# Kernel tuning notes

Measured on AMD Instinct MI355X. Metric: run time of the kernel, lower is better.

## Reference

```python
"""One inference step of a 1-layer hybrid streaming encoder (chunk-causal, CHUNK=64).

Layer: x -> RMSNorm -> ONE combined input projection whose columns are partitioned into
  [MLA q-latent (Q_LORA) | MLA kv-latent (KV_LORA) | MLA decoupled rotary key (ROPE_DIM) | Conformer-conv GLU input (2*CONV_CH)]
  head group A: multi-head latent attention (8 heads, compressed KV latent + shared rotary key),
                block-causal chunk mask
  head group B: Conformer convolution module (GLU -> causal depthwise conv width 31 -> LayerNorm over
                channels -> swish); its final pointwise projection is the shared output projection
  per-group output RMSNorm, concat [MLA 512 | conv 512] -> ONE output projection -> residual add
  -> RMSNorm -> SwiGLU FFN -> residual add; final RMSNorm.

Inputs:
  x_prompt        (BATCH, SEQ, D_MODEL)            first chunks, positions 0..SEQ-1
  x_sample        (DEC_BATCH, DEC_SEQ, D_MODEL)    next frames, positions PAST_LEN..PAST_LEN+DEC_SEQ-1
  cache_kv_latent (DEPTH, DEC_BATCH, PAST_LEN, KV_LORA)  normalised compressed KV latent rows
  cache_k_rope    (DEPTH, DEC_BATCH, PAST_LEN, ROPE_DIM) rotated decoupled rotary key rows
  state_conv      (DEPTH, DEC_BATCH, CONV_W-1, CONV_CH)  last 30 GLU-output rows (depthwise conv input)
  then the weights.
Returns the tuple
  (y_prompt      (BATCH, SEQ, D_MODEL),
   y_sample      (DEC_BATCH, DEC_SEQ, D_MODEL),
   new_kv_prompt (DEPTH, BATCH, SEQ, KV_LORA),
   new_kr_prompt (DEPTH, BATCH, SEQ, ROPE_DIM),
   new_cv_prompt (DEPTH, BATCH, CONV_W-1, CONV_CH),
   new_kv_sample (DEPTH, DEC_BATCH, DEC_SEQ, KV_LORA),
   new_kr_sample (DEPTH, DEC_BATCH, DEC_SEQ, ROPE_DIM),
   new_cv_sample (DEPTH, DEC_BATCH, CONV_W-1, CONV_CH))
"""
import math
import jax, jax.numpy as jnp
from jax import lax

D_MODEL = 1024
BATCH = 8
SEQ = 2048
DEPTH = 1
DEC_BATCH = 16
DEC_SEQ = 16
PAST_LEN = 4096

CHUNK = 64
Q_BLOCK = 128
MIX_WIDTH = D_MODEL
MLA_HEADS = 8
NOPE_DIM = 64
ROPE_DIM = 32
V_DIM = 64
MLA_WIDTH = MLA_HEADS * V_DIM
Q_LORA = 384
KV_LORA = 256
ROPE_THETA = 10000.0
ATTN_SCALE = 1.0 / math.sqrt(NOPE_DIM + ROPE_DIM)
CONV_CH = MIX_WIDTH - MLA_WIDTH
CONV_W = 31
CONV_STATE = CONV_W - 1
D_FF = -(-8 * D_MODEL // (3 * 256)) * 256
IN_WIDTH = Q_LORA + KV_LORA + ROPE_DIM + 2 * CONV_CH
EPS = 1e-6


def rms_norm(x, g):
    xf = x.astype(jnp.float32)
    y = xf * lax.rsqrt(jnp.mean(xf * xf, axis=-1, keepdims=True) + EPS)
    return y.astype(x.dtype) * g


def layer_norm(x, g, b):
    xf = x.astype(jnp.float32)
    mu = jnp.mean(xf, axis=-1, keepdims=True)
    xc = xf - mu
    y = xc * lax.rsqrt(jnp.mean(xc * xc, axis=-1, keepdims=True) + EPS)
    return y.astype(x.dtype) * g + b


def rope_angles(pos):
    inv = 1.0 / (ROPE_THETA ** (jnp.arange(0, ROPE_DIM, 2, dtype=jnp.float32) / ROPE_DIM))
    ang = pos.astype(jnp.float32)[:, None] * inv[None, :]
    return jnp.cos(ang), jnp.sin(ang)


def apply_rope(x, cos, sin):
    xf = x.astype(jnp.float32)
    x1, x2 = xf[..., : ROPE_DIM // 2], xf[..., ROPE_DIM // 2:]
    return jnp.concatenate([x1 * cos - x2 * sin, x2 * cos + x1 * sin], axis=-1).astype(x.dtype)


def latent_attend(q_lat, q_pe, c_kv, k_pe, mask):
    s = (jnp.einsum('bqhc,bkc->bhqk', q_lat, c_kv)
         + jnp.einsum('bqhr,bkr->bhqk', q_pe, k_pe)).astype(jnp.float32) * ATTN_SCALE
    if mask is not None:
        s = jnp.where(mask, s, -1e30)
    p = jax.nn.softmax(s, axis=-1).astype(c_kv.dtype)
    return jnp.einsum('bhqk,bkc->bqhc', p, c_kv)


def token_mixers(hn, pos, ckv_past, kpe_past, conv_past,
                 w_in, g_q, w_uq, g_kv, w_uk, w_uv, w_dw, b_dw, g_cn, b_cn, g_om, g_oc, w_out):
    B, S, _ = hn.shape
    proj = hn @ w_in
    cq, ckv, kpe, conv_in = jnp.split(
        proj, [Q_LORA, Q_LORA + KV_LORA, Q_LORA + KV_LORA + ROPE_DIM], axis=-1)
    cos, sin = rope_angles(pos)
    q = (rms_norm(cq, g_q) @ w_uq).reshape(B, S, MLA_HEADS, NOPE_DIM + ROPE_DIM)
    q_nope, q_pe = q[..., :NOPE_DIM], q[..., NOPE_DIM:]
    q_pe = apply_rope(q_pe, cos[:, None, :], sin[:, None, :])
    q_lat = jnp.einsum('bshd,chd->bshc', q_nope, w_uk)
    ckv = rms_norm(ckv, g_kv)
    kpe = apply_rope(kpe, cos, sin)
    a, gate = jnp.split(conv_in, 2, axis=-1)
    u = a * jax.nn.sigmoid(gate)
    if ckv_past is None:
        nb = S // Q_BLOCK
        k_chunk = jnp.arange(S) // CHUNK

        def block(args):
            qi, ql, qp = args
            q_chunk = (qi * Q_BLOCK + jnp.arange(Q_BLOCK)) // CHUNK
            mask = k_chunk[None, :] <= q_chunk[:, None]
            return latent_attend(ql, qp, ckv, kpe, mask)

        qlb = q_lat.reshape(B, nb, Q_BLOCK, MLA_HEADS, KV_LORA).swapaxes(0, 1)
        qpb = q_pe.reshape(B, nb, Q_BLOCK, MLA_HEADS, ROPE_DIM).swapaxes(0, 1)
        o_lat = lax.map(block, (jnp.arange(nb), qlb, qpb))
        o_lat = o_lat.swapaxes(0, 1).reshape(B, S, MLA_HEADS, KV_LORA)
        conv_full = jnp.pad(u, ((0, 0), (CONV_STATE, 0), (0, 0)))
    else:
        keys_c = jnp.concatenate([ckv_past, ckv], axis=1)
        keys_r = jnp.concatenate([kpe_past, kpe], axis=1)
        o_lat = latent_attend(q_lat, q_pe, keys_c, keys_r, None)
        conv_full = jnp.concatenate([conv_past, u], axis=1)
    o_mla = jnp.einsum('bshc,chd->bshd', o_lat, w_uv).reshape(B, S, MLA_WIDTH)
    dw = lax.conv_general_dilated(conv_full, w_dw[:, None, :], (1,), 'VALID',
                                  dimension_numbers=('NWC', 'WIO', 'NWC'),
                                  feature_group_count=CONV_CH) + b_dw
    conv_out = jax.nn.silu(layer_norm(dw, g_cn, b_cn))
    mixed = jnp.concatenate([rms_norm(o_mla, g_om), rms_norm(conv_out, g_oc)], axis=-1) @ w_out
    new_conv = conv_full[:, -CONV_STATE:]
    return mixed, ckv, kpe, new_conv


def encoder_layer(x, pos, ckv_past, kpe_past, conv_past, ln_mix, ln_ffn, w_gate, w_up, w_down, mix_params):
    mixed, ckv, kpe, new_conv = token_mixers(rms_norm(x, ln_mix), pos, ckv_past, kpe_past, conv_past, *mix_params)
    h = x + mixed
    f = rms_norm(h, ln_ffn)
    h = h + (jax.nn.silu(f @ w_gate) * (f @ w_up)) @ w_down
    return h, ckv, kpe, new_conv


def setup_inputs(seed: int = 0) -> dict:
    key = jax.random.key(seed)
    ks = jax.random.split(key, 32)
    n = lambda k, shape, s: jax.random.normal(k, shape, jnp.float32) * s
    gain = lambda k, shape: 1.0 + 0.05 * jax.random.normal(k, shape, jnp.float32)
    return {
        "x_prompt": n(ks[0], (BATCH, SEQ, D_MODEL), 1.0),
        "x_sample": n(ks[1], (DEC_BATCH, DEC_SEQ, D_MODEL), 1.0),
        "cache_kv_latent": n(ks[2], (DEPTH, DEC_BATCH, PAST_LEN, KV_LORA), 1.0),
        "cache_k_rope": n(ks[3], (DEPTH, DEC_BATCH, PAST_LEN, ROPE_DIM), 1.0),
        "state_conv": n(ks[4], (DEPTH, DEC_BATCH, CONV_STATE, CONV_CH), 0.5),
        "ln_mix": gain(ks[5], (DEPTH, D_MODEL)),
        "w_in": n(ks[6], (DEPTH, D_MODEL, IN_WIDTH), D_MODEL ** -0.5),
        "g_q": gain(ks[7], (DEPTH, Q_LORA)),
        "w_uq": n(ks[8], (DEPTH, Q_LORA, MLA_HEADS * (NOPE_DIM + ROPE_DIM)), Q_LORA ** -0.5),
        "g_kv": gain(ks[9], (DEPTH, KV_LORA)),
        "w_uk": n(ks[10], (DEPTH, KV_LORA, MLA_HEADS, NOPE_DIM), KV_LORA ** -0.5),
        "w_uv": n(ks[11], (DEPTH, KV_LORA, MLA_HEADS, V_DIM), KV_LORA ** -0.5),
        "w_dw": n(ks[12], (DEPTH, CONV_W, CONV_CH), CONV_W ** -0.5),
        "b_dw": n(ks[13], (DEPTH, CONV_CH), 0.02),
        "g_cn": gain(ks[14], (DEPTH, CONV_CH)),
        "b_cn": n(ks[15], (DEPTH, CONV_CH), 0.02),
        "g_om": gain(ks[16], (DEPTH, MLA_WIDTH)),
        "g_oc": gain(ks[17], (DEPTH, CONV_CH)),
        "w_out": n(ks[18], (DEPTH, MIX_WIDTH, D_MODEL), MIX_WIDTH ** -0.5),
        "ln_ffn": gain(ks[19], (DEPTH, D_MODEL)),
        "w_gate": n(ks[20], (DEPTH, D_MODEL, D_FF), D_MODEL ** -0.5),
        "w_up": n(ks[21], (DEPTH, D_MODEL, D_FF), D_MODEL ** -0.5),
        "w_down": n(ks[22], (DEPTH, D_FF, D_MODEL), D_FF ** -0.5),
        "g_final": gain(ks[23], (D_MODEL,)),
    }


def reference(x_prompt, x_sample, cache_kv_latent, cache_k_rope, state_conv,
              ln_mix, w_in, g_q, w_uq, g_kv, w_uk, w_uv, w_dw, b_dw, g_cn, b_cn, g_om, g_oc,
              w_out, ln_ffn, w_gate, w_up, w_down, g_final):
    past_len = cache_kv_latent.shape[2]
    pos_p = jnp.arange(x_prompt.shape[1])
    pos_s = past_len + jnp.arange(x_sample.shape[1])
    hp, hs = x_prompt, x_sample
    kv_p, kr_p, cv_p, kv_s, kr_s, cv_s = [], [], [], [], [], []
    for l in range(DEPTH):
        mix_params = (w_in[l], g_q[l], w_uq[l], g_kv[l], w_uk[l], w_uv[l], w_dw[l], b_dw[l],
                      g_cn[l], b_cn[l], g_om[l], g_oc[l], w_out[l])
        hp, a, b, c = encoder_layer(hp, pos_p, None, None, None, ln_mix[l], ln_ffn[l],
                                    w_gate[l], w_up[l], w_down[l], mix_params)
        kv_p.append(a); kr_p.append(b); cv_p.append(c)
        hs, a, b, c = encoder_layer(hs, pos_s, cache_kv_latent[l], cache_k_rope[l], state_conv[l],
                                    ln_mix[l], ln_ffn[l], w_gate[l], w_up[l], w_down[l], mix_params)
        kv_s.append(a); kr_s.append(b); cv_s.append(c)
    y_prompt = rms_norm(hp, g_final)
    y_sample = rms_norm(hs, g_final)
    return (y_prompt, y_sample,
            jnp.stack(kv_p), jnp.stack(kr_p), jnp.stack(cv_p),
            jnp.stack(kv_s), jnp.stack(kr_s), jnp.stack(cv_s))
```

## Files before the change

kernel.hip:

```cpp
#include <hip/hip_runtime.h>
#include <hip/hip_bf16.h>
#include <cstdio>
#include <cstdint>
#include <cmath>
#define LAS __attribute__((address_space(3)))
#define GAS __attribute__((address_space(1)))

constexpr int DM = 1024, NBATCH = 8, SEQ = 2048, SBATCH = 16, SSEQ = 16, PAST = 4096;
constexpr int TP = NBATCH * SEQ, TS = SBATCH * SSEQ, T = TP + TS;
constexpr int QL = 384, KVL = 256, RD = 32, CC = 512, INW = 1696, NH = 8, DFF = 2816, CW = 31, CST = 30;
constexpr int N1 = 1792, NQ = 768, NKV = 1024, NGU = 2 * DFF;
constexpr float EPS = 1e-6f;
constexpr float QSCALE = 0.10206207261596575f * 1.4426950408889634f;
constexpr int NPOS = SEQ + SSEQ;
constexpr size_t O_Y = 0, O_KVP = (size_t)T * DM, O_KRP = O_KVP + (size_t)TP * KVL, O_CVP = O_KRP + (size_t)TP * RD,
                 O_KVS = O_CVP + (size_t)NBATCH * CST * CC, O_KRS = O_KVS + (size_t)TS * KVL, O_CVS = O_KRS + (size_t)TS * RD, O_END = O_CVS + (size_t)SBATCH * CST * CC;
__device__ __forceinline__ int posidx(int row) { return row < TP ? (row & (SEQ - 1)) : SEQ + ((row - TP) & (SSEQ - 1)); }

namespace pg8 {
#define PG8_LAS __attribute__((address_space(3)))
typedef unsigned short bf16_t;
typedef short bf16x8 __attribute__((ext_vector_type(8)));
typedef float f32x4 __attribute__((ext_vector_type(4)));
typedef unsigned u32x4 __attribute__((ext_vector_type(4)));
constexpr int BM = 256, BK = 64, HALF = 128, HTB = HALF * BK * 2  , STAGE_BYTES = 8 * HTB, NXCD = 8, WGM = 8;

__host__ __device__ __forceinline__ int lds_byte(int r, int c) { const int st = (r >> 4) * 2 + (c >> 5), rr = r & 15, cc = c & 31, ob = rr * 64 + cc * 2; return st * 1024 + (ob ^ (((ob >> 9) & 1) << 5)); }
__host__ __device__ __forceinline__ void stage_rc(int b, int& R, int& C) { const int st = b / 1024, sb = b % 1024, swz = sb ^ (((sb >> 9) & 1) << 5); R = (st >> 1) * 16 + swz / 64; C = (st & 1) * 32 + (swz % 64) / 2; }
__host__ __device__ __forceinline__ int perm32(int rho) { const int n = rho >> 4, i = rho & 15; return 8 * (i >> 2) + 4 * n + (i & 3); }

struct Unit { int pm, pn, kt0, nt, kind; };
struct Gemm { const bf16_t* A; const bf16_t* Bt; int M, N, K; };

struct StaticOrder {
    int nM, nN, nwg, G, c;
    __host__ __device__ void init(int M, int N, int G_, int c_) { nM = M / BM; nN = N / BM; nwg = nM * nN; G = G_; c = c_; }
    __host__ __device__ bool next(int i, Unit& u) const {
        const long L = (long)i * G + c; if (L >= nwg) return false;
        int wgid = (int)L; { const int q = nwg / NXCD, r = nwg % NXCD, xcd = wgid % NXCD, off = wgid / NXCD; wgid = (xcd < r ? xcd * (q + 1) : r * (q + 1) + (xcd - r) * q) + off; }
        const int nig = WGM * nN, gid = wgid / nig, fm = gid * WGM, gsz = (nM - fm) < WGM ? (nM - fm) : WGM;
        u.pm = fm + ((wgid % nig) % gsz); u.pn = (wgid % nig) / gsz; u.kt0 = 0; u.nt = 0; u.kind = 0; return true;
    }
    __device__ __forceinline__ void a_ready(const Unit&) const {}
    __device__ __forceinline__ void done(const Unit&) const {}
};


__device__ __forceinline__ unsigned cvt_pk_bf16(float lo, float hi) { unsigned r; asm volatile("v_cvt_pk_bf16_f32 %0, %1, %2" : "=v"(r) : "v"(lo), "v"(hi)); return r; }
__device__ __forceinline__ u32x4 pack8(f32x4 a, f32x4 b) { u32x4 w; w.x = cvt_pk_bf16(a[0], a[1]); w.y = cvt_pk_bf16(a[2], a[3]); w.z = cvt_pk_bf16(b[0], b[1]); w.w = cvt_pk_bf16(b[2], b[3]); return w; }
__device__ __forceinline__ float sq4(f32x4 v) { return (v[0] * v[0] + v[1] * v[1]) + (v[2] * v[2] + v[3] * v[3]); }
__device__ __forceinline__ float sigm(float x) { return __builtin_amdgcn_rcpf(1.f + __builtin_amdgcn_exp2f(-1.4426950408889634f * x)); }
__device__ __forceinline__ f32x4 sigm4(f32x4 x) { return (f32x4){sigm(x[0]), sigm(x[1]), sigm(x[2]), sigm(x[3])}; }
__device__ __forceinline__ void rope4(const float* tab, f32x4& x1, f32x4& x2) {
    const f32x4 t0 = *(const f32x4*)tab, t1 = *(const f32x4*)(tab + 4);
    const f32x4 c = {t0[0], t0[2], t1[0], t1[2]}, s = {t0[1], t0[3], t1[1], t1[3]};
    const f32x4 y1 = x1 * c - x2 * s, y2 = x2 * c + x1 * s; x1 = y1; x2 = y2;
}

struct EpiBf16 {
    static constexpr bool PERM = true, AFTER_DRAIN = false, HAS_INIT = false;
    bf16_t* O; int ldc; int split_cols; size_t split_stride;
    __device__ __forceinline__ void operator()(const f32x4 (&acc)[2][2][4][2], const Unit& u, int wr, int wc, int fr, int fq) const {
        const int row0 = u.pm * BM + wr * 64 + fr; int colt = u.pn * BM; bf16_t* base = O;
        if (split_cols) { const int t = colt / split_cols; base += (size_t)t * split_stride; colt -= t * split_cols; }
        const int col0 = colt + wc * 32 + 8 * fq;
#pragma unroll
        for (int ai = 0; ai < 2; ++ai)
#pragma unroll
            for (int m = 0; m < 4; ++m) { bf16_t* rowp = base + (size_t)(row0 + ai * HALF + m * 16) * ldc + col0;
#pragma unroll
                for (int bj = 0; bj < 2; ++bj) *(u32x4*)(rowp + bj * HALF) = pack8(acc[ai][bj][m][0], acc[ai][bj][m][1]); }
    }
};

struct EpiProj {
    static constexpr bool PERM = true, AFTER_DRAIN = false, HAS_INIT = false;
    bf16_t *CKVN, *CQ, *KPE, *U; float* out; float* ssq_q; const float* g_kv; const float* rope; PG8_LAS float* ex;
    __device__ __forceinline__ void operator()(const f32x4 (&acc)[2][2][4][2], const Unit& u, int wr, int wc, int fr, int fq) const {
        const bool smp = (u.pm == TP / BM);
        const int rl0 = wr * 64 + fr;
        if (u.pn == 0) {
#pragma unroll
            for (int ai = 0; ai < 2; ++ai)
#pragma unroll
                for (int m = 0; m < 4; ++m) { float s = 0.f;
#pragma unroll
                    for (int bj = 0; bj < 2; ++bj) s += sq4(acc[ai][bj][m][0]) + sq4(acc[ai][bj][m][1]);
                    s += __shfl_xor(s, 16); s += __shfl_xor(s, 32);
                    if (fq == 0) ex[(ai * HALF + rl0 + m * 16) * 4 + wc] = s; }
            asm volatile("s_waitcnt lgkmcnt(0)" ::: "memory"); __builtin_amdgcn_s_barrier(); asm volatile("" ::: "memory");
            const int c0 = wc * 32 + 8 * fq;
            f32x4 g[2][2];
#pragma unroll
            for (int bj = 0; bj < 2; ++bj)
#pragma unroll
                for (int n = 0; n < 2; ++n) g[bj][n] = *(const f32x4*)(g_kv + c0 + bj * HALF + 4 * n);
            float* okv = smp ? out + O_KVS : out + O_KVP + (size_t)u.pm * BM * KVL;
#pragma unroll
            for (int ai = 0; ai < 2; ++ai)
#pragma unroll
                for (int m = 0; m < 4; ++m) { const int rl = ai * HALF + rl0 + m * 16; const f32x4 e = *(const PG8_LAS f32x4*)(ex + rl * 4);
                    const float r = rsqrtf(((e[0] + e[1]) + (e[2] + e[3])) * (1.0f / KVL) + EPS);
                    float* of = okv + (size_t)rl * KVL + c0; bf16_t* ob = CKVN + ((size_t)u.pm * BM + rl) * KVL + c0;
#pragma unroll
                    for (int bj = 0; bj < 2; ++bj) { const f32x4 v0 = acc[ai][bj][m][0] * r * g[bj][0], v1 = acc[ai][bj][m][1] * r * g[bj][1];
                        *(f32x4*)(of + bj * HALF) = v0; *(f32x4*)(of + bj * HALF + 4) = v1; *(u32x4*)(ob + bj * HALF) = pack8(v0, v1); } }
        } else if (u.pn <= 2) {
            const int nbj = (u.pn == 1) ? 2 : 1;
            const int cq0 = (u.pn - 1) * BM + wc * 32 + 8 * fq;
#pragma unroll
            for (int ai = 0; ai < 2; ++ai)
#pragma unroll
                for (int m = 0; m < 4; ++m) { const size_t row = (size_t)u.pm * BM + ai * HALF + rl0 + m * 16; float s = 0.f;
#pragma unroll
                    for (int bj = 0; bj < 2; ++bj) if (bj < nbj) { const f32x4 v0 = acc[ai][bj][m][0], v1 = acc[ai][bj][m][1]; s += sq4(v0) + sq4(v1);
                        *(u32x4*)(CQ + row * QL + cq0 + bj * HALF) = pack8(v0, v1); }
                    s += __shfl_xor(s, 16); s += __shfl_xor(s, 32);
                    if (fq == 0) atomicAdd(ssq_q + row, s);
                    if (u.pn == 2 && wc == 0) { f32x4 x1 = acc[ai][1][m][0], x2 = acc[ai][1][m][1];
                        rope4(rope + ((size_t)posidx((int)row) * 16 + 4 * fq) * 2, x1, x2);
                        float* okr = smp ? out + O_KRS + (row - TP) * RD : out + O_KRP + row * RD;
                        *(f32x4*)(okr + 4 * fq) = x1; *(f32x4*)(okr + 16 + 4 * fq) = x2; *(u32x4*)(KPE + row * RD + 8 * fq) = pack8(x1, x2); } }
        } else {
            const int cu = (u.pn - 3) * HALF + wc * 32 + 8 * fq;
            const bool cvp = !smp && ((u.pm & 7) == 7);
#pragma unroll
            for (int ai = 0; ai < 2; ++ai)
#pragma unroll
                for (int m = 0; m < 4; ++m) { const int rl = ai * HALF + rl0 + m * 16; const size_t row = (size_t)u.pm * BM + rl;
                    const f32x4 u0 = acc[ai][0][m][0] * sigm4(acc[ai][1][m][0]), u1 = acc[ai][0][m][1] * sigm4(acc[ai][1][m][1]);
                    *(u32x4*)(U + row * CC + cu) = pack8(u0, u1);
                    if (smp) { const int r = rl, b = r >> 4, s = r & 15; float* o = out + O_CVS + ((size_t)b * CST + (CST - SSEQ) + s) * CC + cu; *(f32x4*)o = u0; *(f32x4*)(o + 4) = u1; }
                    else if (cvp && rl >= BM - CST) { float* o = out + O_CVP + ((size_t)(u.pm >> 3) * CST + (rl - (BM - CST))) * CC + cu; *(f32x4*)o = u0; *(f32x4*)(o + 4) = u1; } }
        }
    }
};

struct EpiQ {
    static constexpr bool PERM = true, AFTER_DRAIN = false, HAS_INIT = false;
    bf16_t* Q; const float* ssq_q; const float* rope;
    __device__ __forceinline__ void operator()(const f32x4 (&acc)[2][2][4][2], const Unit& u, int wr, int wc, int fr, int fq) const {
        float rr[2][4];
#pragma unroll
        for (int ai = 0; ai < 2; ++ai)
#pragma unroll
            for (int m = 0; m < 4; ++m) rr[ai][m] = ssq_q[(size_t)u.pm * BM + ai * HALF + wr * 64 + m * 16 + fr];
#pragma unroll
        for (int ai = 0; ai < 2; ++ai)
#pragma unroll
            for (int m = 0; m < 4; ++m) { const size_t row = (size_t)u.pm * BM + ai * HALF + wr * 64 + m * 16 + fr;
                const float rq = rsqrtf(rr[ai][m] * (1.0f / QL) + EPS) * QSCALE; const float* tab = rope + (size_t)posidx((int)row) * 32;
#pragma unroll
                for (int bj = 0; bj < 2; ++bj) { const int c0 = u.pn * BM + bj * HALF + wc * 32 + 8 * fq; const int gi = (c0 >> 3) % 12;
                    f32x4 v0 = acc[ai][bj][m][0] * rq, v1 = acc[ai][bj][m][1] * rq;
                    const int g = gi >= 8 ? gi - 8 : 0; f32x4 y1 = v0, y2 = v1; rope4(tab + g * 8, y1, y2);
                    if (gi >= 8) { v0 = y1; v1 = y2; }
                    *(u32x4*)(Q + row * NQ + c0) = pack8(v0, v1); }
                asm volatile("" ::: "memory"); }
    }
};

struct PanelSplitOrder {
    StaticOrder so; int nmini, mt;
    __device__ __forceinline__ void init(int G_, int c_, int K, int mt_, bool minis = true) { so.init(TP, DM, G_, c_); mt = mt_; nmini = minis ? 4 * (K / BK / mt_) : 0; }
    __device__ __forceinline__ bool next(int i, Unit& u) const {
        const long L = (long)i * so.G + so.c;
        if (L < so.nwg) return so.next(i, u);
        const int m = (int)(L - so.nwg); if (m >= nmini) return false;
        u.pm = TP / BM; u.pn = m & 3; u.kt0 = (m >> 2) * mt; u.nt = mt; u.kind = 1; return true;
    }
    __device__ __forceinline__ void a_ready(const Unit&) const {}
    __device__ __forceinline__ void done(const Unit&) const {}
};

struct EpiWo {
    static constexpr bool PERM = true, AFTER_DRAIN = false, HAS_INIT = true;
    const float* xp; bf16_t* HB; float* ssq_h; float* SLAB; int mt; int probe;
    __device__ __forceinline__ void init(f32x4 (&acc)[2][2][4][2], const Unit& u, int wr, int wc, int fr, int fq) const {
        const int cb = u.pn * BM + wc * 32 + 8 * fq;
        if (u.kind == 0) {
#pragma unroll
            for (int ai = 0; ai < 2; ++ai)
#pragma unroll
                for (int m = 0; m < 4; ++m) { const float* xr = xp + ((size_t)u.pm * BM + ai * HALF + wr * 64 + m * 16 + fr) * DM + cb;
#pragma unroll
                    for (int bj = 0; bj < 2; ++bj)
#pragma unroll
                        for (int n = 0; n < 2; ++n) acc[ai][bj][m][n] = *(const f32x4*)(xr + bj * HALF + 4 * n); }
        } else {
#pragma unroll
            for (int ai = 0; ai < 2; ++ai)
#pragma unroll
                for (int m = 0; m < 4; ++m)
#pragma unroll
                    for (int bj = 0; bj < 2; ++bj)
#pragma unroll
                        for (int n = 0; n < 2; ++n) acc[ai][bj][m][n] = (f32x4){0.f, 0.f, 0.f, 0.f};
        }
    }
    __device__ __forceinline__ void operator()(const f32x4 (&acc)[2][2][4][2], const Unit& u, int wr, int wc, int fr, int fq) const {
        const int cb = u.pn * BM + wc * 32 + 8 * fq;
        if (probe == 2) {
#pragma unroll
            for (int ai = 0; ai < 2; ++ai)
#pragma unroll
                for (int bj = 0; bj < 2; ++bj)
#pragma unroll
                    for (int m = 0; m < 4; ++m) asm volatile("" :: "v"(acc[ai][bj][m][0]), "v"(acc[ai][bj][m][1]));
            return; }
        if (u.kind == 0) {
#pragma unroll
            for (int ai = 0; ai < 2; ++ai)
#pragma unroll
                for (int m = 0; m < 4; ++m) { const size_t row = (size_t)u.pm * BM + ai * HALF + wr * 64 + m * 16 + fr; float s = 0.f;
#pragma unroll
                    for (int bj = 0; bj < 2; ++bj) { *(u32x4*)(HB + row * DM + cb + bj * HALF) = pack8(acc[ai][bj][m][0], acc[ai][bj][m][1]); s += sq4(acc[ai][bj][m][0]) + sq4(acc[ai][bj][m][1]); }
                    s += __shfl_xor(s, 16); s += __shfl_xor(s, 32);
                    if (fq == 0) atomicAdd(ssq_h + row, s); }
        } else { const int sl = u.kt0 / mt;
#pragma unroll
            for (int ai = 0; ai < 2; ++ai)
#pragma unroll
                for (int m = 0; m < 4; ++m) { const int rl = ai * HALF + wr * 64 + m * 16 + fr;
#pragma unroll
                    for (int bj = 0; bj < 2; ++bj) { float* sp = SLAB + ((size_t)sl * BM + rl) * DM + cb + bj * HALF; *(f32x4*)sp = acc[ai][bj][m][0]; *(f32x4*)(sp + 4) = acc[ai][bj][m][1]; } }
        }
    }
};

struct EpiGU {
    static constexpr bool PERM = true, AFTER_DRAIN = false, HAS_INIT = false;
    bf16_t* ACT; const float* ssq_h;
    __device__ __forceinline__ void operator()(const f32x4 (&acc)[2][2][4][2], const Unit& u, int wr, int wc, int fr, int fq) const {
        const int c0 = u.pn * HALF + wc * 32 + 8 * fq;
        float rr[2][4];
#pragma unroll
        for (int ai = 0; ai < 2; ++ai)
#pragma unroll
            for (int m = 0; m < 4; ++m) rr[ai][m] = ssq_h[(size_t)u.pm * BM + ai * HALF + wr * 64 + m * 16 + fr];
#pragma unroll
        for (int ai = 0; ai < 2; ++ai)
#pragma unroll
            for (int m = 0; m < 4; ++m) { const size_t row = (size_t)u.pm * BM + ai * HALF + wr * 64 + m * 16 + fr;
                const float r = rsqrtf(rr[ai][m] * (1.0f / DM) + EPS);
                const f32x4 g0 = acc[ai][0][m][0] * r, g1 = acc[ai][0][m][1] * r, u0 = acc[ai][1][m][0] * r, u1 = acc[ai][1][m][1] * r;
                *(u32x4*)(ACT + row * DFF + c0) = pack8(g0 * sigm4(g0) * u0, g1 * sigm4(g1) * u1); }
    }
};

struct EpiDown {
    static constexpr bool PERM = true, AFTER_DRAIN = false, HAS_INIT = true;
    bf16_t* H2; const bf16_t* HB; float* SLAB; int mt;
    __device__ __forceinline__ void init(f32x4 (&acc)[2][2][4][2], const Unit& u, int wr, int wc, int fr, int fq) const {
        const int cb = u.pn * BM + wc * 32 + 8 * fq;
        if (u.kind == 0) {
#pragma unroll
            for (int ai = 0; ai < 2; ++ai)
#pragma unroll
                for (int m = 0; m < 4; ++m) { const bf16_t* p = HB + ((size_t)u.pm * BM + ai * HALF + wr * 64 + m * 16 + fr) * DM + cb;
#pragma unroll
                    for (int bj = 0; bj < 2; ++bj) { const u32x4 h = *(const u32x4*)(p + bj * HALF);
                        acc[ai][bj][m][0] = (f32x4){__uint_as_float(h.x << 16), __uint_as_float(h.x & 0xffff0000u), __uint_as_float(h.y << 16), __uint_as_float(h.y & 0xffff0000u)};
                        acc[ai][bj][m][1] = (f32x4){__uint_as_float(h.z << 16), __uint_as_float(h.z & 0xffff0000u), __uint_as_float(h.w << 16), __uint_as_float(h.w & 0xffff0000u)}; } }
        } else {
#pragma unroll
            for (int ai = 0; ai < 2; ++ai)
#pragma unroll
                for (int m = 0; m < 4; ++m)
#pragma unroll
                    for (int bj = 0; bj < 2; ++bj)
#pragma unroll
                        for (int n = 0; n < 2; ++n) acc[ai][bj][m][n] = (f32x4){0.f, 0.f, 0.f, 0.f};
        }
    }
    __device__ __forceinline__ void operator()(const f32x4 (&acc)[2][2][4][2], const Unit& u, int wr, int wc, int fr, int fq) const {
        const int sl = u.kt0 / mt; const int cb = u.pn * BM + wc * 32 + 8 * fq;
        if (u.kind == 0) {
#pragma unroll
            for (int ai = 0; ai < 2; ++ai)
#pragma unroll
                for (int m = 0; m < 4; ++m) { bf16_t* p = H2 + ((size_t)u.pm * BM + ai * HALF + wr * 64 + m * 16 + fr) * DM + cb;
#pragma unroll
                    for (int bj = 0; bj < 2; ++bj) *(u32x4*)(p + bj * HALF) = pack8(acc[ai][bj][m][0], acc[ai][bj][m][1]); }
        } else {
#pragma unroll
            for (int ai = 0; ai < 2; ++ai)
#pragma unroll
                for (int m = 0; m < 4; ++m) { const int rl = ai * HALF + wr * 64 + m * 16 + fr;
#pragma unroll
                    for (int bj = 0; bj < 2; ++bj) { float* p = SLAB + ((size_t)sl * BM + rl) * DM + cb + bj * HALF; *(f32x4*)p = acc[ai][bj][m][0]; *(f32x4*)(p + 4) = acc[ai][bj][m][1]; } }
        }
    }
};

template <class Epi, class Sched, bool ALIGN_EPI = false, bool SP2 = false>
__device__ __forceinline__ void gemm_phase(PG8_LAS unsigned char* lds, const Gemm g, const Sched& S, const Epi& E) {
    int tid_ = threadIdx.x; asm volatile("" : "+v"(tid_));
    const int tid = tid_, wid = __builtin_amdgcn_readfirstlane(tid >> 6), lane = tid & 63, wr = wid >> 2, wc = wid & 3, fr = lane & 15, fq = lane >> 4;
    int K_ = g.K; asm volatile("" : "+s"(K_));
    const int K = K_, nt = K / BK;
    unsigned voffA[2], voffB[2];
#pragma unroll
    for (int i = 0; i < 2; ++i) { int R, C; stage_rc(tid * 16 + i * 8192, R, C); const int Rb = Epi::PERM ? ((R & ~31) + perm32(R & 31)) : R;
        voffA[i] = (unsigned)(R * K + C) * 2u; voffB[i] = (unsigned)(Rb * K + C) * 2u; }
    const size_t kstep = (size_t)(BK * 2);
    const size_t hstep = (size_t)HALF * K * 2;
    const size_t tstep = 2 * hstep;
    const unsigned ldsw = (unsigned)wid * 1024u;
    const int aoff = lds_byte(wr * 64 + fr, fq * 8), boff = lds_byte(wc * 32 + fr, fq * 8);
#define PG8_SA(b, h) (((b) * 2 + (h)) * HTB)
#define PG8_SB(b, h) ((4 + (b) * 2 + (h)) * HTB)
#define PG8_STAGE(bufoff, gbase, voff) do { _Pragma("unroll") for (int _i = 0; _i < 2; ++_i) \
        __builtin_amdgcn_global_load_lds((const unsigned*)((const char*)(gbase) + (voff)[_i]), (PG8_LAS unsigned*)(lds + (bufoff) + ldsw + _i * 8192), 16, 0, 0); } while (0)
#define PG8_LDA(dst, b, h) do { _Pragma("unroll") for (int m = 0; m < 4; ++m) _Pragma("unroll") for (int k = 0; k < 2; ++k) dst[m][k] = *(const PG8_LAS bf16x8*)(lds + PG8_SA(b, h) + aoff + m * 2048 + k * 1024); } while (0)
#define PG8_LDB(dst, b, h) do { _Pragma("unroll") for (int n = 0; n < 2; ++n) _Pragma("unroll") for (int k = 0; k < 2; ++k) dst[n][k] = *(const PG8_LAS bf16x8*)(lds + PG8_SB(b, h) + boff + n * 2048 + k * 1024); } while (0)
#define PG8_MMA(ai, bj, At, Bt) do { __builtin_amdgcn_s_setprio(1); _Pragma("unroll") for (int m = 0; m < 4; ++m) _Pragma("unroll") for (int n = 0; n < 2; ++n) _Pragma("unroll") for (int k = 0; k < 2; ++k) \
        acc[ai][bj][m][n] = __builtin_amdgcn_mfma_f32_16x16x32_bf16(Bt[n][k], At[m][k], acc[ai][bj][m][n], 0, 0, 0); __builtin_amdgcn_s_setprio(0); } while (0)
#define PG8_WAIT_V(n) asm volatile("s_waitcnt vmcnt(" #n ")" ::: "memory")
#define PG8_WAIT_L(n) asm volatile("s_waitcnt lgkmcnt(" #n ")" ::: "memory")
#define PG8_BAR __builtin_amdgcn_s_barrier()
#define PG8_SCHED __builtin_amdgcn_sched_barrier(0)
    Unit cur, nxt; int ui = 0;
    if (!S.next(0, cur)) return;
    f32x4 acc[2][2][4][2];
#define PG8_ACC_INIT(u) do { if constexpr (Epi::HAS_INIT) { int t3 = tid; asm volatile("" : "+v"(t3)); E.init(acc, (u), wr, wc, t3 & 15, (t3 >> 4) & 3); } else { \
        _Pragma("unroll") for (int a = 0; a < 2; ++a) _Pragma("unroll") for (int b = 0; b < 2; ++b) _Pragma("unroll") for (int m = 0; m < 4; ++m) _Pragma("unroll") for (int n = 0; n < 2; ++n) acc[a][b][m][n] = (f32x4){0.f, 0.f, 0.f, 0.f}; } } while (0)
    PG8_ACC_INIT(cur);
    bf16x8 At[4][2], B0[2][2], B1[2][2];
#define PG8_UA(u) ((const char*)g.A + (size_t)(u).pm * tstep + (size_t)(u).kt0 * kstep)
#define PG8_UB(u) ((const char*)g.Bt + (size_t)(u).pn * tstep + (size_t)(u).kt0 * kstep)
    const char* cA = PG8_UA(cur); const char* cB = PG8_UB(cur);
    S.a_ready(cur);
    if constexpr (SP2) {
        PG8_STAGE(PG8_SB(0, 0), cB, voffB); PG8_STAGE(PG8_SB(0, 1), cB + hstep, voffB); PG8_STAGE(PG8_SA(0, 0), cA, voffA); PG8_STAGE(PG8_SA(0, 1), cA + hstep, voffA);
        if (wr == 1) PG8_BAR;
        PG8_WAIT_V(2); PG8_BAR;
        PG8_STAGE(PG8_SB(1, 0), cB + kstep, voffB); PG8_STAGE(PG8_SA(1, 0), cA + kstep, voffA); PG8_STAGE(PG8_SB(1, 1), cB + hstep + kstep, voffB);
        PG8_WAIT_V(6); PG8_BAR;
    } else {
        PG8_STAGE(PG8_SB(0, 0), cB, voffB); PG8_STAGE(PG8_SA(0, 0), cA, voffA); PG8_STAGE(PG8_SB(0, 1), cB + hstep, voffB); PG8_STAGE(PG8_SA(0, 1), cA + hstep, voffA);
        if (wr == 1) PG8_BAR;
        PG8_WAIT_V(4); PG8_BAR;
        PG8_STAGE(PG8_SB(1, 0), cB + kstep, voffB); PG8_STAGE(PG8_SA(1, 0), cA + kstep, voffA); PG8_STAGE(PG8_SB(1, 1), cB + hstep + kstep, voffB);
        PG8_WAIT_V(6); PG8_BAR;
    }
    for (;;) {
        const bool has_next = S.next(ui + 1, nxt);
        const char* nA = has_next ? PG8_UA(nxt) : cA; const char* nB = has_next ? PG8_UB(nxt) : cB;
        const int unt = cur.nt ? cur.nt : nt;
        for (int t = 0; t < unt; t += 2) {
            const bool last = (t == unt - 2);
            const char* a1 = cA + (size_t)(t + 1) * kstep;
            const char* a2 = last ? nA : cA + (size_t)(t + 2) * kstep; const char* b2 = last ? nB : cB + (size_t)(t + 2) * kstep;
            const char* a3 = a2 + kstep; const char* b3 = b2 + kstep;
            if (last && has_next) S.a_ready(nxt);
            if constexpr (SP2) {
            PG8_LDB(B0, 0, 0); PG8_LDB(B1, 0, 1); PG8_SCHED; PG8_LDA(At, 0, 0); PG8_STAGE(PG8_SA(1, 1), a1 + hstep, voffA);
            PG8_WAIT_V(8); PG8_WAIT_L(0); PG8_BAR; PG8_MMA(0, 0, At, B0); PG8_MMA(0, 1, At, B1); PG8_BAR; PG8_SCHED;
            PG8_LDA(At, 0, 1); PG8_STAGE(PG8_SB(0, 0), b2, voffB); PG8_STAGE(PG8_SB(0, 1), b2 + hstep, voffB); PG8_STAGE(PG8_SA(0, 0), a2, voffA);
            PG8_WAIT_V(8); PG8_WAIT_L(0); PG8_BAR; PG8_MMA(1, 0, At, B0); PG8_MMA(1, 1, At, B1); PG8_BAR; PG8_SCHED;
            PG8_LDB(B0, 1, 0); PG8_LDB(B1, 1, 1); PG8_SCHED; PG8_LDA(At, 1, 0); PG8_STAGE(PG8_SA(0, 1), a2 + hstep, voffA);
            PG8_WAIT_V(8); PG8_WAIT_L(0); PG8_BAR; PG8_MMA(0, 0, At, B0); PG8_MMA(0, 1, At, B1); PG8_BAR; PG8_SCHED;
            PG8_LDA(At, 1, 1); PG8_STAGE(PG8_SB(1, 0), b3, voffB); PG8_STAGE(PG8_SB(1, 1), b3 + hstep, voffB); PG8_STAGE(PG8_SA(1, 0), a3, voffA);
            PG8_WAIT_V(8); PG8_WAIT_L(0); PG8_BAR; PG8_MMA(1, 0, At, B0); PG8_MMA(1, 1, At, B1); PG8_BAR; PG8_SCHED;
            } else {
            PG8_LDB(B0, 0, 0); PG8_SCHED; PG8_LDA(At, 0, 0); PG8_STAGE(PG8_SA(1, 1), a1 + hstep, voffA);
            PG8_WAIT_L(8); PG8_BAR; PG8_WAIT_L(0); PG8_MMA(0, 0, At, B0); PG8_BAR; PG8_SCHED;
            PG8_LDB(B1, 0, 1); PG8_STAGE(PG8_SB(0, 0), b2, voffB);
            PG8_BAR; PG8_WAIT_L(0); PG8_MMA(0, 1, At, B1); PG8_BAR;
            PG8_LDA(At, 0, 1); PG8_STAGE(PG8_SA(0, 0), a2, voffA);
            PG8_BAR; PG8_WAIT_L(0); PG8_MMA(1, 0, At, B0); PG8_BAR; PG8_SCHED;
            PG8_STAGE(PG8_SB(0, 1), b2 + hstep, voffB);
            PG8_WAIT_V(6); PG8_BAR; PG8_MMA(1, 1, At, B1); PG8_BAR;
            PG8_LDB(B0, 1, 0); PG8_SCHED; PG8_LDA(At, 1, 0); PG8_STAGE(PG8_SA(0, 1), a2 + hstep, voffA);
            PG8_WAIT_L(8); PG8_BAR; PG8_WAIT_L(0); PG8_MMA(0, 0, At, B0); PG8_BAR; PG8_SCHED;
            PG8_LDB(B1, 1, 1); PG8_STAGE(PG8_SB(1, 0), b3, voffB);
            PG8_BAR; PG8_WAIT_L(0); PG8_MMA(0, 1, At, B1); PG8_BAR;
            PG8_LDA(At, 1, 1); PG8_STAGE(PG8_SA(1, 0), a3, voffA);
            PG8_BAR; PG8_WAIT_L(0); PG8_MMA(1, 0, At, B0); PG8_BAR; PG8_SCHED;
            PG8_STAGE(PG8_SB(1, 1), b3 + hstep, voffB);
            PG8_WAIT_V(6); PG8_BAR; PG8_MMA(1, 1, At, B1); PG8_BAR;
            }
        }
        if constexpr (ALIGN_EPI) { if (wr == 0) PG8_BAR; }
        if constexpr (!Epi::AFTER_DRAIN) { int t2 = tid; asm volatile("" : "+v"(t2)); const int fr2 = t2 & 15, fq2 = (t2 >> 4) & 3;
            E(acc, cur, wr, wc, fr2, fq2); S.done(cur); }
        if (!has_next) break;
        PG8_ACC_INIT(nxt);
        cur = nxt; cA = nA; cB = nB; ++ui;
        if constexpr (ALIGN_EPI) { if (wr == 1) PG8_BAR; }
    }
    PG8_WAIT_V(0);
    if constexpr (!ALIGN_EPI) { if (wr == 0) PG8_BAR; }
    PG8_BAR;
    if constexpr (Epi::AFTER_DRAIN) { E.fused(acc, cur, wr, wc, fr, fq, lds, wid, lane); S.done(cur); }
#undef PG8_ACC_INIT
#undef PG8_UA
#undef PG8_UB
#undef PG8_SA
#undef PG8_SB
#undef PG8_STAGE
#undef PG8_LDA
#undef PG8_LDB
#undef PG8_MMA
#undef PG8_WAIT_V
#undef PG8_WAIT_L
#undef PG8_BAR
#undef PG8_SCHED
}
}
namespace att {
using bf16x8 = __attribute__((ext_vector_type(8))) short;
using s16x4 = __attribute__((ext_vector_type(4))) short;
using f32x16 = __attribute__((ext_vector_type(16))) float;
using f32x4 = __attribute__((ext_vector_type(4))) float;
using u32x4 = __attribute__((ext_vector_type(4))) unsigned;
using u32x2 = __attribute__((ext_vector_type(2))) unsigned;
typedef unsigned short bf16;
typedef LAS char* lptr;
typedef short v4i16_t __attribute__((ext_vector_type(4)));
#define SBAR() __builtin_amdgcn_sched_barrier(0)
__device__ __forceinline__ int crow(int r, int hi) { return (r & 3) + 8 * (r >> 2) + 4 * hi; }
__device__ __forceinline__ void glds16(const void* gsrc, unsigned lds_dst) { unsigned keep;
    asm volatile("s_mov_b32 %0, m0\n\ts_mov_b32 m0, %2\n\ts_nop 0\n\tglobal_load_lds_dwordx4 %1, off\n\ts_mov_b32 m0, %0" : "=&s"(keep) : "v"(gsrc), "s"(lds_dst) : "memory"); }
__device__ __forceinline__ float max3f(float a, float b, float c) { float r; asm("v_max3_f32 %0, %1, %2, %3" : "=v"(r) : "v"(a), "v"(b), "v"(c)); return r; }
__device__ __forceinline__ float max2f(float a, float b) { float r; asm("v_max_f32_e32 %0, %1, %2" : "=v"(r) : "v"(a), "v"(b)); return r; }
typedef float f32x2_t __attribute__((ext_vector_type(2))); typedef __bf16 bf16x2_t __attribute__((ext_vector_type(2)));
__device__ __forceinline__ unsigned cvtpk_s(float lo, float hi) { f32x2_t v = {lo, hi}; bf16x2_t b = __builtin_convertvector(v, bf16x2_t); return __builtin_bit_cast(unsigned, b); }
__device__ __forceinline__ unsigned short f2bf(float f) { unsigned u = __builtin_bit_cast(unsigned, f); return (unsigned short)((u + 0x7fffu + ((u >> 16) & 1u)) >> 16); }
__device__ __forceinline__ float wave_sum(float v) {
#pragma unroll
    for (int o = 1; o < 64; o <<= 1) v += __shfl_xor(v, o);
    return v;
}
#define WAIT_ALL_BAR() asm volatile("s_waitcnt vmcnt(0) lgkmcnt(0)\n\ts_barrier" ::: "memory")

constexpr int KSLOT = 12288, VSLOT = 8192;
constexpr int L_K = 0, L_V = 2 * KSLOT, L_WS = L_V + 2 * VSLOT, L_OST = L_WS + 8 * 256, L_END = L_OST + 8 * 4096;

__device__ __forceinline__ void qkt6(f32x16& p0, f32x16& p1, const char* Kslot, const bf16x8* qr, int r32, int hi) {
    const char* kb = Kslot + hi * 1024 + r32 * 16;
    const f32x16 z = f32x16{};
#pragma unroll
    for (int d0 = 0; d0 < 6; ++d0) {
        const bf16x8 b0 = *reinterpret_cast<const bf16x8*>(kb + d0 * 2048);
        const bf16x8 b1 = *reinterpret_cast<const bf16x8*>(kb + d0 * 2048 + 512);
        if (d0 == 0) { p0 = __builtin_amdgcn_mfma_f32_32x32x16_bf16(b0, qr[0], z, 0, 0, 0); p1 = __builtin_amdgcn_mfma_f32_32x32x16_bf16(b1, qr[0], z, 0, 0, 0); }
        else { p0 = __builtin_amdgcn_mfma_f32_32x32x16_bf16(b0, qr[d0], p0, 0, 0, 0); p1 = __builtin_amdgcn_mfma_f32_32x32x16_bf16(b1, qr[d0], p1, 0, 0, 0); } }
}
__device__ __forceinline__ float rowmax(const f32x16& p0, const f32x16& p1) {
    float a = max3f(p0[0], p0[1], p1[0]), b = max3f(p0[2], p0[3], p1[1]); a = max3f(a, p1[2], p1[3]);
#pragma unroll
    for (int r = 4; r < 16; r += 4) { a = max3f(a, p0[r], p0[r + 1]); b = max3f(b, p0[r + 2], p0[r + 3]); a = max3f(a, p1[r], p1[r + 1]); b = max3f(b, p1[r + 2], p1[r + 3]); }
    const float m = max2f(a, b);
    auto rr = __builtin_amdgcn_permlane32_swap(__float_as_uint(m), __float_as_uint(m), false, false);
    return max2f(__uint_as_float(rr[0]), __uint_as_float(rr[1]));
}
__device__ __forceinline__ void pv(f32x16* o, int vb, bf16x8 pa0, bf16x8 pa1, bf16x8 pa2, bf16x8 pa3) {
#pragma unroll
    for (int d0 = 0; d0 < 2; ++d0) { s16x4 lo[4], hi[4];
#pragma unroll
        for (int ks = 0; ks < 4; ++ks) {
            asm volatile("ds_read_b64_tr_b16 %0,%1 offset:%c2" : "=&v"(lo[ks]) : "v"(vb), "i"(d0 * 4096 + ks * 1024) : "memory");
            asm volatile("ds_read_b64_tr_b16 %0,%1 offset:%c2" : "=&v"(hi[ks]) : "v"(vb), "i"(d0 * 4096 + ks * 1024 + 512) : "memory"); }
        asm volatile("s_waitcnt lgkmcnt(0)" ::: "memory"); SBAR();
#define PK(k) (bf16x8){lo[k][0], lo[k][1], lo[k][2], lo[k][3], hi[k][0], hi[k][1], hi[k][2], hi[k][3]}
        o[d0] = __builtin_amdgcn_mfma_f32_32x32x16_bf16(pa0, PK(0), o[d0], 0, 0, 0);
        o[d0] = __builtin_amdgcn_mfma_f32_32x32x16_bf16(pa1, PK(1), o[d0], 0, 0, 0);
        o[d0] = __builtin_amdgcn_mfma_f32_32x32x16_bf16(pa2, PK(2), o[d0], 0, 0, 0);
        o[d0] = __builtin_amdgcn_mfma_f32_32x32x16_bf16(pa3, PK(3), o[d0], 0, 0, 0);
#undef PK
    }
}

__device__ __forceinline__ void prompt_unit(int b, int h, int qb, const bf16* Q, const bf16* __restrict__ KN, const bf16* __restrict__ KPE, const bf16* __restrict__ V, bf16* O, char* shm) {
    int tid_ = threadIdx.x; asm volatile("" : "+v"(tid_)); const int tid = tid_, lane = tid & 63, r32 = lane & 31, hi = lane >> 5; const int wid = __builtin_amdgcn_readfirstlane(tid >> 6);
    const long rowbase = (long)b * SEQ; const int q0 = qb * 256;
    const bf16* Qw = Q + (rowbase + q0 + wid * 32) * NQ + h * 96;
    const unsigned lds0 = (unsigned)(uintptr_t)shm;
    float* wsf = (float*)(shm + L_WS) + wid * 64;
    const bf16* ksrc = KN + (rowbase + lane) * 512 + h * 64 + wid * 8;
    const bf16* psrc = KPE + (rowbase + lane) * RD + (wid & 3) * 8;
    const bf16* vsrc = V + (rowbase + 16 * (wid & 3) + (lane >> 2)) * 512 + h * 64 + (wid >> 2) * 32 + (lane & 3) * 8;
    const unsigned kdst = lds0 + L_K + wid * 1024, pdst = lds0 + L_K + (8 + (wid & 3)) * 1024, vdst = lds0 + L_V + wid * 1024;
#define DMA_KV(t, sl) do { glds16(ksrc + (long)(t) * 64 * 512, (unsigned)__builtin_amdgcn_readfirstlane(kdst + (sl) * KSLOT)); \
        if (wid < 4) glds16(psrc + (long)(t) * 64 * RD, (unsigned)__builtin_amdgcn_readfirstlane(pdst + (sl) * KSLOT)); \
        glds16(vsrc + (long)(t) * 64 * 512, (unsigned)__builtin_amdgcn_readfirstlane(vdst + (sl) * VSLOT)); } while (0)
    const int vb0 = (int)(lds0 + L_V) + ((lane >> 4) & 1) * 32 + (lane & 3) * 8 + (4 * hi + ((lane & 15) >> 2)) * 64;
    const char* Kbase = shm + L_K;
    const int NT = 4 * qb + 4, nvis = 4 * qb + (wid >> 1) + 1;
    DMA_KV(0, 0);
    bf16x8 qr[6];
#pragma unroll
    for (int d0 = 0; d0 < 6; ++d0) qr[d0] = *reinterpret_cast<const bf16x8*>(&Qw[(long)r32 * NQ + d0 * 16 + hi * 8]);
    float m = -1e30f, l = 0.f; f32x16 o[2]; o[0] = f32x16{}; o[1] = f32x16{};
    WAIT_ALL_BAR();
    for (int t = 0; t < NT; ++t) {
        const int cur = t & 1;
        if (t + 1 < NT) DMA_KV(t + 1, cur ^ 1);
        if (t < nvis) {
            f32x16 p0, p1;
            qkt6(p0, p1, Kbase + cur * KSLOT, qr, r32, hi);
            const float rm = rowmax(p0, p1);
            const float mn = __builtin_fmaxf(m, rm); const float f = __builtin_amdgcn_exp2f(m - mn); m = mn;
            float sacc = 0.f;
#pragma unroll
            for (int r = 0; r < 16; ++r) { p0[r] = __builtin_amdgcn_exp2f(p0[r] - mn); p1[r] = __builtin_amdgcn_exp2f(p1[r] - mn); sacc += p0[r] + p1[r]; }
            l = l * f + sacc;
            if (__any(f != 1.0f)) {
                if (hi == 0) wsf[r32] = f;
                asm volatile("s_waitcnt lgkmcnt(0)" ::: "memory");
#pragma unroll
                for (int r = 0; r < 16; ++r) { const float fr_ = wsf[crow(r, hi)]; o[0][r] *= fr_; o[1][r] *= fr_; }
            }
            u32x4 pw0 = {cvtpk_s(p0[0], p0[1]), cvtpk_s(p0[2], p0[3]), cvtpk_s(p0[4], p0[5]), cvtpk_s(p0[6], p0[7])};
            u32x4 pw1 = {cvtpk_s(p0[8], p0[9]), cvtpk_s(p0[10], p0[11]), cvtpk_s(p0[12], p0[13]), cvtpk_s(p0[14], p0[15])};
            u32x4 pw2 = {cvtpk_s(p1[0], p1[1]), cvtpk_s(p1[2], p1[3]), cvtpk_s(p1[4], p1[5]), cvtpk_s(p1[6], p1[7])};
            u32x4 pw3 = {cvtpk_s(p1[8], p1[9]), cvtpk_s(p1[10], p1[11]), cvtpk_s(p1[12], p1[13]), cvtpk_s(p1[14], p1[15])};
            pv(o, vb0 + cur * VSLOT, __builtin_bit_cast(bf16x8, pw0), __builtin_bit_cast(bf16x8, pw1), __builtin_bit_cast(bf16x8, pw2), __builtin_bit_cast(bf16x8, pw3));
        }
        WAIT_ALL_BAR();
    }
    { auto rr = __builtin_amdgcn_permlane32_swap(__float_as_uint(l), __float_as_uint(l), false, false); l = __uint_as_float(rr[0]) + __uint_as_float(rr[1]); }
    if (hi == 0) wsf[32 + r32] = l;
    asm volatile("s_waitcnt lgkmcnt(0)" ::: "memory");
    float rli[16];
#pragma unroll
    for (int r = 0; r < 16; ++r) rli[r] = __builtin_amdgcn_rcpf(wsf[32 + crow(r, hi)]);
    bf16* Ow = O + (rowbase + q0 + wid * 32) * 512 + h * 64;
    { bf16* stg = (bf16*)(shm + L_OST) + wid * 2048;
#pragma unroll
        for (int r = 0; r < 16; ++r) { const int orow = crow(r, hi);
#pragma unroll
            for (int d0 = 0; d0 < 2; ++d0) stg[orow * 64 + d0 * 32 + r32] = f2bf(o[d0][r] * rli[r]); }
        asm volatile("s_waitcnt lgkmcnt(0)" ::: "memory");
#pragma unroll
        for (int i = 0; i < 4; ++i) { const int row = i * 8 + (lane >> 3), ch = lane & 7; const u32x4 v = *(const u32x4*)(stg + row * 64 + ch * 8); *(u32x4*)(Ow + (long)row * 512 + ch * 8) = v; } }
    asm volatile("s_waitcnt lgkmcnt(0)\n\ts_barrier" ::: "memory");
#undef DMA_KV
}

constexpr int DQS = 592, D_QL = 0, D_KT = 128 * DQS, D_END = D_KT + 64 * DQS;
__device__ __forceinline__ void decode_unit(int b, int sp, const bf16* Q, const bf16* __restrict__ WUKn, const float* __restrict__ cache_kv, const float* __restrict__ cache_kr,
                                            const bf16* __restrict__ CKVN, const bf16* __restrict__ KPE, float* PART, float* ML, lptr shm) {
    int tid_ = threadIdx.x; asm volatile("" : "+v"(tid_)); const int tid = tid_, lane = tid & 63, fr = lane & 15, g = lane >> 4; const int w = __builtin_amdgcn_readfirstlane(tid >> 6);
    const lptr QLp = shm + D_QL, KTp = shm + D_KT;
    const float* kc = cache_kv + ((size_t)b * PAST + (size_t)sp * 256) * KVL; const float* kr = cache_kr + ((size_t)b * PAST + (size_t)sp * 256) * RD;
    f32x4 pre[9];
#define DEC_LOAD(t) do { const float* kc_ = kc + (size_t)(t) * 64 * KVL + tid * 4; _Pragma("unroll") for (int i_ = 0; i_ < 8; ++i_) pre[i_] = *(const f32x4*)(kc_ + i_ * 2048); \
        pre[8] = *(const f32x4*)(kr + (size_t)(t) * 64 * RD + tid * 4); } while (0)
#define DEC_STORE() do { _Pragma("unroll") for (int i_ = 0; i_ < 8; ++i_) { u32x2 w_; w_.x = cvtpk_s(pre[i_][0], pre[i_][1]); w_.y = cvtpk_s(pre[i_][2], pre[i_][3]); \
            *(LAS u32x2*)(KTp + ((tid >> 6) + 8 * i_) * DQS + (tid & 63) * 8) = w_; } \
        { const int a_ = tid & 7; u32x2 w_; w_.x = cvtpk_s(pre[8][0], pre[8][1]); w_.y = cvtpk_s(pre[8][2], pre[8][3]); \
            *(LAS u32x2*)(KTp + (tid >> 3) * DQS + 512 + 16 * (a_ & 3) + 8 * (a_ >> 2)) = w_; } } while (0)
    DEC_LOAD(0);
    __syncthreads();
    const bf16* qrow = Q + ((size_t)TP + b * SSEQ + fr) * NQ + w * 96;
    *(LAS u32x4*)(QLp + (16 * w + fr) * DQS + 512 + 16 * g) = *(const u32x4*)(qrow + 64 + 8 * g);
    { const bf16x8 qf0 = *(const bf16x8*)(qrow + 8 * g), qf1 = *(const bf16x8*)(qrow + 32 + 8 * g);
#pragma unroll 4
        for (int cb = 0; cb < 16; ++cb) { const bf16* wr_ = WUKn + (size_t)(16 * cb + fr) * 512 + w * 64 + 8 * g;
            f32x4 a = {0.f, 0.f, 0.f, 0.f};
            a = __builtin_amdgcn_mfma_f32_16x16x32_bf16(*(const bf16x8*)wr_, qf0, a, 0, 0, 0);
            a = __builtin_amdgcn_mfma_f32_16x16x32_bf16(*(const bf16x8*)(wr_ + 32), qf1, a, 0, 0, 0);
            u32x2 w_; w_.x = cvtpk_s(a[0], a[1]); w_.y = cvtpk_s(a[2], a[3]);
            *(LAS u32x2*)(QLp + (16 * w + fr) * DQS + (16 * cb + 4 * g) * 2) = w_; } }
    DEC_STORE();
    __syncthreads();
    const int NT = 4 + (sp == 15 ? 1 : 0);
    float m = -1e30f, l = 0.f; f32x4 o[16];
#pragma unroll
    for (int cb = 0; cb < 16; ++cb) o[cb] = (f32x4){0.f, 0.f, 0.f, 0.f};
    for (int t = 0; t < NT; ++t) {
        if (t + 1 < 4) DEC_LOAD(t + 1);
        f32x4 s[4];
#pragma unroll
        for (int kb = 0; kb < 4; ++kb) s[kb] = (f32x4){0.f, 0.f, 0.f, 0.f};
#pragma unroll
        for (int ds = 0; ds < 9; ++ds) { const bf16x8 qf = *(const LAS bf16x8*)(QLp + (16 * w + fr) * DQS + (32 * ds + 8 * g) * 2);
#pragma unroll
            for (int kb = 0; kb < 4; ++kb) { const bf16x8 kf = *(const LAS bf16x8*)(KTp + (16 * kb + fr) * DQS + (32 * ds + 8 * g) * 2);
                s[kb] = __builtin_amdgcn_mfma_f32_16x16x32_bf16(kf, qf, s[kb], 0, 0, 0); } }
        if (t == 4) { s[1] = (f32x4){-1e30f, -1e30f, -1e30f, -1e30f}; s[2] = s[1]; s[3] = s[1]; }
        float rm = __builtin_fmaxf(__builtin_fmaxf(s[0][0], s[0][1]), __builtin_fmaxf(s[0][2], s[0][3]));
#pragma unroll
        for (int kb = 1; kb < 4; ++kb) rm = __builtin_fmaxf(rm, __builtin_fmaxf(__builtin_fmaxf(s[kb][0], s[kb][1]), __builtin_fmaxf(s[kb][2], s[kb][3])));
        rm = __builtin_fmaxf(rm, __shfl_xor(rm, 16)); rm = __builtin_fmaxf(rm, __shfl_xor(rm, 32));
        const float mn = __builtin_fmaxf(m, rm), f = __builtin_amdgcn_exp2f(m - mn); m = mn;
        float ls = 0.f;
#pragma unroll
        for (int kb = 0; kb < 4; ++kb)
#pragma unroll
            for (int i = 0; i < 4; ++i) { s[kb][i] = __builtin_amdgcn_exp2f(s[kb][i] - mn); ls += s[kb][i]; }
        l = l * f + ls;
#pragma unroll
        for (int cb = 0; cb < 16; ++cb) o[cb] *= f;
        u32x4 pw[2];
#pragma unroll
        for (int s2 = 0; s2 < 2; ++s2) pw[s2] = (u32x4){cvtpk_s(s[2 * s2][0], s[2 * s2][1]), cvtpk_s(s[2 * s2][2], s[2 * s2][3]), cvtpk_s(s[2 * s2 + 1][0], s[2 * s2 + 1][1]), cvtpk_s(s[2 * s2 + 1][2], s[2 * s2 + 1][3])};
#pragma unroll
        for (int cb = 0; cb < 16; ++cb)
#pragma unroll
            for (int s2 = 0; s2 < 2; ++s2) { const lptr va = KTp + (32 * s2 + 4 * g + (fr >> 2)) * DQS + (16 * cb + 4 * (fr & 3)) * 2;
                const s16x4 lo = __builtin_bit_cast(s16x4, __builtin_amdgcn_ds_read_tr16_b64_v4i16((LAS v4i16_t*)va));
                const s16x4 hh = __builtin_bit_cast(s16x4, __builtin_amdgcn_ds_read_tr16_b64_v4i16((LAS v4i16_t*)(va + 16 * DQS)));
                const bf16x8 vf = {lo[0], lo[1], lo[2], lo[3], hh[0], hh[1], hh[2], hh[3]};
                o[cb] = __builtin_amdgcn_mfma_f32_16x16x32_bf16(vf, __builtin_bit_cast(bf16x8, pw[s2]), o[cb], 0, 0, 0); }
        __syncthreads();
        if (t + 1 < NT) {
            if (t + 1 < 4) { DEC_STORE(); }
            else {
                for (int idx = tid; idx < 16 * 36; idx += 512) { const int key = idx / 36, ch = idx - key * 36; const size_t row = (size_t)TP + b * SSEQ + key;
                    const u32x4 v = (ch < 32) ? *(const u32x4*)(CKVN + row * KVL + ch * 8) : *(const u32x4*)(KPE + row * RD + (ch - 32) * 8);
                    *(LAS u32x4*)(KTp + key * DQS + ch * 16) = v; }
                for (int idx = tid; idx < 48 * 37; idx += 512) { const int key = 16 + idx / 37, ch = idx % 37; *(LAS u32x4*)(KTp + key * DQS + ch * 16) = (u32x4){0u, 0u, 0u, 0u}; }
            }
        }
        __syncthreads();
    }
    l += __shfl_xor(l, 16); l += __shfl_xor(l, 32);
    const size_t prow = ((size_t)(b * 16 + sp) * 128 + 16 * w + fr);
#pragma unroll
    for (int cb = 0; cb < 16; ++cb) *(f32x4*)(PART + prow * 256 + 16 * cb + 4 * g) = o[cb];
    if (g == 0) { ML[prow * 2] = m; ML[prow * 2 + 1] = l; }
#undef DEC_LOAD
#undef DEC_STORE
}

__device__ __forceinline__ void combine_item(int b, int tok, const float* PART, const float* ML, const bf16* __restrict__ Wkv_t, bf16* OMLA, lptr shm) {
    int tid_ = threadIdx.x; asm volatile("" : "+v"(tid_)); const int tid = tid_, lane = tid & 63; const int h = __builtin_amdgcn_readfirstlane(tid >> 6);
    LAS float* OL = (LAS float*)shm;
    float mv[16], lv[16], M = -1e30f;
#pragma unroll
    for (int s = 0; s < 16; ++s) { const size_t pr = ((size_t)(b * 16 + s) * 128 + 16 * h + tok); mv[s] = ML[pr * 2]; lv[s] = ML[pr * 2 + 1]; M = __builtin_fmaxf(M, mv[s]); }
    f32x4 acc = {0.f, 0.f, 0.f, 0.f}; float L = 0.f;
#pragma unroll
    for (int s = 0; s < 16; ++s) { const size_t pr = ((size_t)(b * 16 + s) * 128 + 16 * h + tok); const float wgt = __builtin_amdgcn_exp2f(mv[s] - M);
        L += wgt * lv[s]; acc += *(const f32x4*)(PART + pr * 256 + 4 * lane) * wgt; }
    const float rl = 1.0f / L;
    __syncthreads();
    *(LAS f32x4*)(OL + h * 256 + 4 * lane) = acc * rl;
    __syncthreads();
    const bf16* wrow = Wkv_t + (size_t)(512 + h * 64 + lane) * KVL;
    float sum = 0.f;
#pragma unroll 4
    for (int c8 = 0; c8 < 32; ++c8) { const u32x4 wv = *(const u32x4*)(wrow + c8 * 8); const f32x4 o0 = *(const LAS f32x4*)(OL + h * 256 + c8 * 8), o1 = *(const LAS f32x4*)(OL + h * 256 + c8 * 8 + 4);
        sum += o0[0] * __uint_as_float(wv.x << 16) + o0[1] * __uint_as_float(wv.x & 0xffff0000u) + o0[2] * __uint_as_float(wv.y << 16) + o0[3] * __uint_as_float(wv.y & 0xffff0000u)
             + o1[0] * __uint_as_float(wv.z << 16) + o1[1] * __uint_as_float(wv.z & 0xffff0000u) + o1[2] * __uint_as_float(wv.w << 16) + o1[3] * __uint_as_float(wv.w & 0xffff0000u); }
    OMLA[((size_t)TP + b * SSEQ + tok) * 512 + h * 64 + lane] = f2bf(sum);
}

constexpr int M_UH = 0, M_WDW = 62 * 1024, M_END = M_WDW + 31 * 2048;
template <int NR> __device__ __forceinline__ void mix_rows(lptr UH, const LAS float* WDW, int lrow0, size_t grow0, const float* bdw, const float* gcn, const float* bcn,
                                                           const bf16* __restrict__ OMLA, bf16* MIX, int lane) {
    float acc[NR][8];
#pragma unroll
    for (int r = 0; r < NR; ++r)
#pragma unroll
        for (int e = 0; e < 8; ++e) acc[r][e] = bdw[e];
#pragma unroll 4
    for (int j = 0; j < CW; ++j) {
        const f32x4 w0 = *(const LAS f32x4*)(WDW + j * 512 + 8 * lane), w1 = *(const LAS f32x4*)(WDW + j * 512 + 8 * lane + 4);
#pragma unroll
        for (int r = 0; r < NR; ++r) { const u32x4 uv = *(const LAS u32x4*)(UH + (lrow0 + r + j) * 1024 + 16 * lane);
            acc[r][0] += __uint_as_float(uv.x << 16) * w0[0]; acc[r][1] += __uint_as_float(uv.x & 0xffff0000u) * w0[1];
            acc[r][2] += __uint_as_float(uv.y << 16) * w0[2]; acc[r][3] += __uint_as_float(uv.y & 0xffff0000u) * w0[3];
            acc[r][4] += __uint_as_float(uv.z << 16) * w1[0]; acc[r][5] += __uint_as_float(uv.z & 0xffff0000u) * w1[1];
            acc[r][6] += __uint_as_float(uv.w << 16) * w1[2]; acc[r][7] += __uint_as_float(uv.w & 0xffff0000u) * w1[3]; }
    }
#pragma unroll
    for (int r = 0; r < NR; ++r) {
        float s = 0.f;
#pragma unroll
        for (int e = 0; e < 8; ++e) s += acc[r][e];
        const float mu = wave_sum(s) * (1.0f / CC);
        float q = 0.f;
#pragma unroll
        for (int e = 0; e < 8; ++e) { acc[r][e] -= mu; q += acc[r][e] * acc[r][e]; }
        const float rs = rsqrtf(wave_sum(q) * (1.0f / CC) + EPS);
        float q2 = 0.f;
#pragma unroll
        for (int e = 0; e < 8; ++e) { const float ln = acc[r][e] * rs * gcn[e] + bcn[e]; const float co = ln * __builtin_amdgcn_rcpf(1.f + __builtin_amdgcn_exp2f(-1.4426950408889634f * ln)); acc[r][e] = co; q2 += co * co; }
        const float r2 = rsqrtf(wave_sum(q2) * (1.0f / CC) + EPS);
        const size_t row = grow0 + r;
        u32x4 ov; ov.x = cvtpk_s(acc[r][0] * r2, acc[r][1] * r2); ov.y = cvtpk_s(acc[r][2] * r2, acc[r][3] * r2); ov.z = cvtpk_s(acc[r][4] * r2, acc[r][5] * r2); ov.w = cvtpk_s(acc[r][6] * r2, acc[r][7] * r2);
        *(u32x4*)(MIX + row * DM + 512 + 8 * lane) = ov;
        const u32x4 om = *(const u32x4*)(OMLA + row * 512 + 8 * lane);
        float x[8] = {__uint_as_float(om.x << 16), __uint_as_float(om.x & 0xffff0000u), __uint_as_float(om.y << 16), __uint_as_float(om.y & 0xffff0000u),
                      __uint_as_float(om.z << 16), __uint_as_float(om.z & 0xffff0000u), __uint_as_float(om.w << 16), __uint_as_float(om.w & 0xffff0000u)};
        float q3 = 0.f;
#pragma unroll
        for (int e = 0; e < 8; ++e) q3 += x[e] * x[e];
        const float r3 = rsqrtf(wave_sum(q3) * (1.0f / 512.0f) + EPS);
        u32x4 o2; o2.x = cvtpk_s(x[0] * r3, x[1] * r3); o2.y = cvtpk_s(x[2] * r3, x[3] * r3); o2.z = cvtpk_s(x[4] * r3, x[5] * r3); o2.w = cvtpk_s(x[6] * r3, x[7] * r3);
        *(u32x4*)(MIX + row * DM + 8 * lane) = o2;
    }
}
#undef SBAR
}

constexpr int NWAVES = 8;
#ifndef MK_N_LAUNCHES
#define MK_N_LAUNCHES 1
#endif
constexpr int NPHASE = 11;
#ifndef MK_DUP
#define MK_DUP 0
#endif
constexpr int N_LAUNCHES = MK_N_LAUNCHES;

constexpr size_t MiB = 1u << 20;
constexpr size_t WS_CTL = 0, CTL_ZERO_BYTES = 512 * 1024;
constexpr size_t WS_W1 = 1 * MiB, WS_WQ = 5 * MiB, WS_WKV = 6 * MiB, WS_WO = 7 * MiB, WS_WGU = 9 * MiB, WS_WD = 20 * MiB, WS_WUKN = 25 * MiB + 512 * 1024, WS_ROPE = 26 * MiB;
constexpr size_t WS_XN = 27 * MiB, WS_MIX = WS_XN, WS_CQ = 60 * MiB, WS_CKVN = 73 * MiB, WS_KPE = 82 * MiB, WS_U = 84 * MiB, WS_Q = 101 * MiB, WS_ACT = 27 * MiB;
constexpr size_t WS_H2 = 126 * MiB;
constexpr size_t WS_SLAB6 = 208 * MiB, WS_SLAB8 = 212 * MiB;
constexpr int MT6 = 4, MT8 = 4;
constexpr size_t WS_KN = 126 * MiB, WS_V = 142 * MiB, WS_OMLA = 158 * MiB, WS_HB = 175 * MiB, WS_PART = 208 * MiB, WS_ML = 240 * MiB, WS_END = 241 * MiB;
static_assert(WS_W1 + (size_t)N1 * DM * 2 <= WS_WQ && WS_WQ + (size_t)NQ * QL * 2 <= WS_WKV && WS_WKV + (size_t)NKV * KVL * 2 <= WS_WO && WS_WO + (size_t)DM * DM * 2 <= WS_WGU &&
              WS_WGU + (size_t)NGU * DM * 2 <= WS_WD && WS_WD + (size_t)DM * DFF * 2 <= WS_WUKN && WS_WUKN + (size_t)KVL * 512 * 2 <= WS_ROPE && WS_ROPE + (size_t)NPOS * 16 * 8 <= WS_XN, "weight map");
static_assert(WS_XN + (size_t)T * DM * 2 <= WS_CQ && WS_CQ + (size_t)T * QL * 2 <= WS_CKVN && WS_CKVN + (size_t)T * KVL * 2 <= WS_KPE && WS_KPE + (size_t)T * RD * 2 <= WS_U &&
              WS_U + (size_t)T * CC * 2 <= WS_Q && WS_Q + (size_t)T * NQ * 2 <= WS_KN && WS_ACT + (size_t)T * DFF * 2 <= WS_KN && WS_KN + (size_t)TP * 512 * 2 <= WS_V &&
              WS_V + (size_t)TP * 512 * 2 <= WS_OMLA && WS_OMLA + (size_t)T * 512 * 2 <= WS_HB && WS_HB + (size_t)T * DM * 2 <= WS_PART && WS_PART + (size_t)256 * 128 * 256 * 4 <= WS_ML &&
              WS_ML + (size_t)256 * 128 * 2 * 4 <= WS_END, "activation map");
constexpr int CW_TMO = 0, CW_CODE = 1, CW_BAR = 4096, CW_CNT6 = 8192, CW_SSQ_Q = 16384, CW_SSQ_H = CW_SSQ_Q + T;
static_assert((size_t)(CW_SSQ_H + T) * 4 <= CTL_ZERO_BYTES, "CTL words inside the memset region");
constexpr int RING_OFF = 0, RING_BYTES = 131072, EX_OFF = RING_BYTES, LDSCTL_OFF = EX_OFF + 4096, MISC_OFF = LDSCTL_OFF + 320, LDS_BYTES = 147456;
static_assert(MISC_OFF + 128 <= LDS_BYTES && att::L_END <= RING_BYTES && att::D_END <= RING_BYTES && att::M_END <= RING_BYTES, "LDS map");

typedef unsigned short bf16;
typedef unsigned v4u __attribute__((ext_vector_type(4)));
typedef float f32x4 __attribute__((ext_vector_type(4)));
typedef GAS unsigned gu32;
#define RLX_AGENT __ATOMIC_RELAXED, __HIP_MEMORY_SCOPE_AGENT
#define LDS_WAIT() asm volatile("s_waitcnt lgkmcnt(0)" ::: "memory")
#define VM_WAIT() asm volatile("s_waitcnt vmcnt(0)" ::: "memory")
__device__ __forceinline__ unsigned f2bf(float f) { unsigned u = __builtin_bit_cast(unsigned, f); return (u + 0x7fffu + ((u >> 16) & 1u)) >> 16; }
__device__ __forceinline__ unsigned pk2(float lo, float hi) { return f2bf(lo) | (f2bf(hi) << 16); }

#define XB_TMO      128
#define XB_XCNT(j)  (256  + 64 * (j))
#define XB_XSUB(j)  (1280 + 64 * (j))
#define XB_XGEN(j)  (2304 + 64 * (j))
#define XB_TOP      3328
#define XB_TOPGEN   3392
#define XCD_BAR_WORDS 3456
#define XB_SPIN_CAP (1u << 18)

__device__ __forceinline__ unsigned xb_ld(unsigned* p)              { return __hip_atomic_load(p, __ATOMIC_RELAXED, __HIP_MEMORY_SCOPE_AGENT); }
__device__ __forceinline__ unsigned xb_add(unsigned* p, unsigned v) { return __hip_atomic_fetch_add(p, v, __ATOMIC_RELAXED, __HIP_MEMORY_SCOPE_AGENT); }
__device__ __forceinline__ unsigned xb_xcc_id() { return (unsigned)__builtin_amdgcn_s_getreg((3 << 11) | 20) & 0xFu; }
#define XB_SPIN(cond, bar) do { unsigned _sp = 0; while (cond) { __builtin_amdgcn_s_sleep(1); \
    if ((++_sp & 255u) == 0u) { if (xb_ld(&(bar)[XB_TMO])) break; if (_sp > XB_SPIN_CAP) { atomicAdd(&(bar)[XB_TMO], 1u); break; } } } } while (0)

struct XcdBarrier {
    unsigned* bar; unsigned x;
    volatile LAS unsigned* st;
};

__device__ __forceinline__ XcdBarrier xcd_barrier_post(unsigned* bar, volatile LAS unsigned* st) {
    XcdBarrier b; b.bar = bar; b.x = xb_xcc_id(); b.st = st;
    if (threadIdx.x == 0) (void)xb_add(&bar[XB_XCNT(b.x)], 1u);
    return b;
}
__device__ __forceinline__ void xcd_barrier_complete(unsigned* bar, unsigned x, unsigned& nloc, unsigned& nx) {
    const unsigned G = gridDim.x * gridDim.y * gridDim.z;
    unsigned sum, cnt, mine, sp = 0u;
    for (;;) {
        sum = 0u; cnt = 0u; mine = 0u;
#pragma unroll
        for (unsigned j = 0; j < 16; ++j) { const unsigned c = xb_ld(&bar[XB_XCNT(j)]); sum += c; cnt += (c > 0u) ? 1u : 0u; mine = (j == x) ? c : mine; }
        if (sum == G) break;
        __builtin_amdgcn_s_sleep(1);
        if ((++sp & 255u) == 0u) { if (xb_ld(&bar[XB_TMO])) break; if (sp > XB_SPIN_CAP) { atomicAdd(&bar[XB_TMO], 1u); break; } }
    }
    nloc = mine > 0u ? mine : 1u; nx = cnt > 0u ? cnt : 1u;
}

__device__ __forceinline__ void xcd_barrier(const XcdBarrier& b) {
    asm volatile("s_waitcnt vmcnt(0)" ::: "memory");
    __syncthreads();
    if (threadIdx.x == 0) {
        unsigned* bar = b.bar;
        __builtin_amdgcn_s_waitcnt(0);
        unsigned nloc = b.st[0], nx = b.st[1];
        if (nloc == 0u) { xcd_barrier_complete(bar, b.x, nloc, nx); b.st[0] = nloc; b.st[1] = nx; }
        const unsigned old = xb_add(&bar[XB_XSUB(b.x)], 1u);
        const unsigned gen = old / nloc;
        if (old + 1u == (gen + 1u) * nloc) {
            __builtin_amdgcn_fence(__ATOMIC_RELEASE, "agent");
            asm volatile("s_waitcnt vmcnt(0)" ::: "memory");
            const unsigned og = xb_add(&bar[XB_TOP], 1u);
            const unsigned tg = og / nx;
            if (og + 1u == (tg + 1u) * nx) xb_add(&bar[XB_TOPGEN], 1u);
            else XB_SPIN(xb_ld(&bar[XB_TOPGEN]) == tg, bar);
            __builtin_amdgcn_fence(__ATOMIC_ACQUIRE, "agent");
            xb_add(&bar[XB_XGEN(b.x)], 1u);
            asm volatile("s_waitcnt vmcnt(0)" ::: "memory");
        } else {
            XB_SPIN(xb_ld(&bar[XB_XGEN(b.x)]) == gen, bar);
            __builtin_amdgcn_fence(__ATOMIC_ACQUIRE, "agent");
            asm volatile("s_waitcnt vmcnt(0)" ::: "memory");
        }
    }
    __syncthreads();
}


template <class Src> __device__ __forceinline__ void p0_transpose_item(const Src& S, int K, bf16* WT, LAS float* scr, int item, int lane) {
    const int nblk = Src::N / 32, kb = item / nblk, nb = item % nblk, k0 = 64 * kb, n0 = 32 * nb;
#pragma unroll 8
    for (int i = 0; i < 32; ++i) { const int kk = 2 * i + (lane >> 5); scr[kk * 33 + (lane & 31)] = S.load(k0 + kk, n0 + (lane & 31)); }
    LDS_WAIT(); asm volatile("" ::: "memory");
    const int c = lane & 7;
#pragma unroll
    for (int j = 0; j < 4; ++j) { const int n = (lane >> 3) + 8 * j; const LAS float* s = scr + (8 * c) * 33 + n;
        v4u o; o.x = pk2(s[0 * 33], s[1 * 33]); o.y = pk2(s[2 * 33], s[3 * 33]); o.z = pk2(s[4 * 33], s[5 * 33]); o.w = pk2(s[6 * 33], s[7 * 33]);
        *(GAS v4u*)(WT + (size_t)(n0 + n) * K + k0 + 8 * c) = o; }
    LDS_WAIT(); asm volatile("" ::: "memory");
}
struct SrcW1 { static constexpr int N = N1; const float* w;
    __device__ __forceinline__ float load(int k, int n) const { int col;
        if (n < 256) col = QL + n;
        else if (n < 640) col = n - 256;
        else if (n < 672) { const int p = n - 640; col = QL + KVL + ((p >> 2) & 1) * 16 + 4 * (p >> 3) + (p & 3); }
        else if (n < 768) return 0.f;
        else { const int q = (n - 768) & 255, t = (n - 768) >> 8; col = QL + KVL + RD + ((q >> 7) ? CC : 0) + 128 * t + (q & 127); }
        return w[(size_t)k * INW + col]; } };
struct SrcWq { static constexpr int N = NQ; const float* w; const float* g;
    __device__ __forceinline__ float load(int k, int n) const { const int h = n / 96, r = n - h * 96; int col = h * 96 + r;
        if (r >= 64) { const int p = r - 64; col = h * 96 + 64 + ((p >> 2) & 1) * 16 + 4 * (p >> 3) + (p & 3); }
        return w[(size_t)k * NQ + col] * g[k]; } };
struct SrcWkv { static constexpr int N = NKV; const float* w;
    __device__ __forceinline__ float load(int k, int n) const { return w[(size_t)k * 512 + (n & 511)]; } };
struct SrcWo { static constexpr int N = DM; const float* w; const float* g;
    __device__ __forceinline__ float load(int k, int n) const { return w[(size_t)k * DM + n] * g[k & 511]; } };
struct SrcWgu { static constexpr int N = NGU; const float* w; const float* ln;
    __device__ __forceinline__ float load(int k, int n) const { const int t = n >> 8, q = n & 255, j = 128 * t + (q & 127); return w[(size_t)k * DFF + j] * ln[k]; } };
struct SrcWd { static constexpr int N = DM; const float* w;
    __device__ __forceinline__ float load(int k, int n) const { return w[(size_t)k * DM + n]; } };

__device__ __forceinline__ void rms_row(const float* xrow, const float* g, bf16* out_bf, float* out_f32, int lane, const float* slab = nullptr, int nslab = 0, const bf16* hbrow = nullptr) {
    const GAS f32x4* xr = (const GAS f32x4*)xrow + lane; const GAS f32x4* gr = (const GAS f32x4*)g + lane;
    f32x4 v[4]; float s = 0.f;
    if (hbrow) {
#pragma unroll
        for (int j = 0; j < 4; ++j) { const unsigned long long h = ((const GAS unsigned long long*)hbrow + lane)[64 * j]; const unsigned lo = (unsigned)h, hi = (unsigned)(h >> 32);
            v[j] = (f32x4){__uint_as_float(lo << 16), __uint_as_float(lo & 0xffff0000u), __uint_as_float(hi << 16), __uint_as_float(hi & 0xffff0000u)}; }
    } else {
#pragma unroll
        for (int j = 0; j < 4; ++j) v[j] = xr[64 * j];
    }
    if (slab) for (int sl = 0; sl < nslab; ++sl) { const GAS f32x4* sr = (const GAS f32x4*)(slab + (size_t)sl * 256 * DM) + lane;
#pragma unroll
        for (int j = 0; j < 4; ++j) v[j] += sr[64 * j]; }
#pragma unroll
    for (int j = 0; j < 4; ++j) s += (v[j].x * v[j].x + v[j].y * v[j].y) + (v[j].z * v[j].z + v[j].w * v[j].w);
    const float r = rsqrtf(att::wave_sum(s) * (1.0f / DM) + EPS);
#pragma unroll
    for (int j = 0; j < 4; ++j) { const f32x4 o = v[j] * r * gr[64 * j];
        if (out_bf) { GAS unsigned long long* o8 = (GAS unsigned long long*)out_bf + lane; o8[64 * j] = (unsigned long long)pk2(o.x, o.y) | ((unsigned long long)pk2(o.z, o.w) << 32); }
        else ((GAS f32x4*)out_f32 + lane)[64 * j] = o; }
}

struct Args { const float* in[24]; float* out; unsigned char* ws; int ph_lo, ph_hi; };
__global__ void __launch_bounds__(NWAVES * 64, 2) mk_fwd(Args args) {
    extern __shared__ __attribute__((aligned(16))) unsigned char lds[];
    LAS unsigned char* const ldsp = (LAS unsigned char*)lds;
    volatile LAS unsigned* const MISC = (volatile LAS unsigned*)(ldsp + MISC_OFF);
    const int tid0 = threadIdx.x, wave = __builtin_amdgcn_readfirstlane(tid0 >> 6);
#define PHASE_IDS() int tid = tid0; asm volatile("" : "+v"(tid)); const int lane = tid & 63; const int gtid = (int)blockIdx.x * (NWAVES * 64) + tid; (void)lane; (void)gtid
    const int G = gridDim.x; const int vcu = (G % 8 == 0) ? ((int)blockIdx.x % 8) * (G / 8) + (int)blockIdx.x / 8 : (int)blockIdx.x;
    unsigned char* const ws = args.ws; float* const out = args.out;
    gu32* const ctl = (gu32*)(ws + WS_CTL);
    const float *x_p = args.in[0], *x_s = args.in[1], *cache_kv = args.in[2], *cache_kr = args.in[3], *st_conv = args.in[4], *ln_mix = args.in[5], *w_in = args.in[6], *g_q = args.in[7],
                *w_uq = args.in[8], *g_kv = args.in[9], *w_uk = args.in[10], *w_uv = args.in[11], *w_dw = args.in[12], *b_dw = args.in[13], *g_cn = args.in[14], *b_cn = args.in[15],
                *g_om = args.in[16], *g_oc = args.in[17], *w_out = args.in[18], *ln_ffn = args.in[19], *w_gate = args.in[20], *w_up = args.in[21], *w_down = args.in[22], *g_final = args.in[23];
    bf16 *W1t = (bf16*)(ws + WS_W1), *Wq_t = (bf16*)(ws + WS_WQ), *Wkv_t = (bf16*)(ws + WS_WKV), *Wo_t = (bf16*)(ws + WS_WO), *Wgu_t = (bf16*)(ws + WS_WGU), *Wd_t = (bf16*)(ws + WS_WD), *WUKn = (bf16*)(ws + WS_WUKN);
    float* ROPE = (float*)(ws + WS_ROPE);
    bf16 *XN = (bf16*)(ws + WS_XN), *MIX = (bf16*)(ws + WS_MIX), *CQ = (bf16*)(ws + WS_CQ), *CKVN = (bf16*)(ws + WS_CKVN), *KPE = (bf16*)(ws + WS_KPE), *U = (bf16*)(ws + WS_U), *Q = (bf16*)(ws + WS_Q),
         *ACT = (bf16*)(ws + WS_ACT), *KN = (bf16*)(ws + WS_KN), *V = (bf16*)(ws + WS_V), *OMLA = (bf16*)(ws + WS_OMLA), *HB = (bf16*)(ws + WS_HB);
    float *PART = (float*)(ws + WS_PART), *ML = (float*)(ws + WS_ML), *SSQ_Q = (float*)(ws + WS_CTL) + CW_SSQ_Q, *SSQ_H = (float*)(ws + WS_CTL) + CW_SSQ_H, *Y = out + O_Y;

    for (int u = tid0; u < (LDS_BYTES - LDSCTL_OFF) / 4; u += NWAVES * 64) ((LAS unsigned*)(ldsp + LDSCTL_OFF))[u] = 0u;
    __syncthreads();
    XcdBarrier bar; bar.bar = (unsigned*)(ctl + CW_BAR); bar.x = 0; bar.st = nullptr;
    if (N_LAUNCHES != NPHASE) bar = xcd_barrier_post((unsigned*)(ctl + CW_BAR), MISC + 8);
#define GRID_BAR() do { if (N_LAUNCHES == NPHASE) { if (tid0 == 0) __hip_atomic_store(ctl + CW_TMO, 0xBADBA0u, RLX_AGENT); } else { xcd_barrier(bar); } } while (0)
    const int lo = args.ph_lo, hi = args.ph_hi;
#define IN(k) (lo <= (k) && (k) < hi)
#define BOTH(k) (IN(k) && IN((k) + 1))
    const int gw = vcu * NWAVES + wave, NGW = G * NWAVES, NGT = G * NWAVES * 64;

    for (int rep_ = 0; rep_ < 1 + ((MK_DUP >> 0) & 1); ++rep_)
    if (IN(0)) {
        PHASE_IDS();
        LAS float* scr = (LAS float*)(ldsp + RING_OFF + wave * 16384);
        constexpr int I_1 = (DM / 64) * (N1 / 32), I_Q = (QL / 64) * (NQ / 32), I_KV = (KVL / 64) * (NKV / 32), I_O = (DM / 64) * (DM / 32), I_GU = (DM / 64) * (NGU / 32), I_D = (DFF / 64) * (DM / 32);
        constexpr int NITEMS = I_1 + I_Q + I_KV + I_O + I_GU + I_D;
        for (int it = gw; it < NITEMS; it += NGW) {
            int r = it;
            if (r < I_1) { p0_transpose_item(SrcW1{w_in}, DM, W1t, scr, r, lane); continue; } r -= I_1;
            if (r < I_Q) { p0_transpose_item(SrcWq{w_uq, g_q}, QL, Wq_t, scr, r, lane); continue; } r -= I_Q;
            if (r < I_KV) { const bool second = (r % (NKV / 32)) * 32 >= 512; p0_transpose_item(SrcWkv{second ? w_uv : w_uk}, KVL, Wkv_t, scr, r, lane); continue; } r -= I_KV;
            if (r < I_O) { const bool second = (r / (DM / 32)) * 64 >= 512; p0_transpose_item(SrcWo{w_out, second ? g_oc : g_om}, DM, Wo_t, scr, r, lane); continue; } r -= I_O;
            if (r < I_GU) { const bool up = (((r % (NGU / 32)) * 32) & 255) >= 128; p0_transpose_item(SrcWgu{up ? w_up : w_gate, ln_ffn}, DM, Wgu_t, scr, r, lane); continue; } r -= I_GU;
            p0_transpose_item(SrcWd{w_down}, DFF, Wd_t, scr, r, lane);
        }
        for (int m = gw; m < T; m += NGW) rms_row(m < TP ? x_p + (size_t)m * DM : x_s + (size_t)(m - TP) * DM, ln_mix, XN + (size_t)m * DM, nullptr, lane);
        for (int i = gtid; i < NPOS * 16; i += NGT) { const int pi = i >> 4, fi = i & 15; const int pos = pi < SEQ ? pi : PAST + (pi - SEQ);
            const double ang = (double)pos * exp2(-(double)fi * 0.8304820237218406);
            ROPE[2 * i] = (float)cos(ang); ROPE[2 * i + 1] = (float)sin(ang); }
        for (int i = gtid; i < KVL * 512 / 4; i += NGT) { const f32x4 v = *(const f32x4*)(w_uk + (size_t)i * 4); *(unsigned long long*)(WUKn + (size_t)i * 4) = (unsigned long long)pk2(v.x, v.y) | ((unsigned long long)pk2(v.z, v.w) << 32); }
        for (int i = gtid; i < SBATCH * (CST - SSEQ) * CC / 4; i += NGT) { const int c4 = i % (CC / 4), r = (i / (CC / 4)) % (CST - SSEQ), b = i / ((CC / 4) * (CST - SSEQ));
            *(f32x4*)(out + O_CVS + ((size_t)b * CST + r) * CC + c4 * 4) = *(const f32x4*)(st_conv + ((size_t)b * CST + SSEQ + r) * CC + c4 * 4); }
        if (BOTH(0)) GRID_BAR();
        if ((MK_DUP >> 20) & 1) { GRID_BAR(); GRID_BAR(); GRID_BAR(); GRID_BAR(); }
    }
    if (IN(1)) {
        pg8::Gemm g{XN, W1t, T, N1, DM}; pg8::StaticOrder S; S.init(T, N1, G, (int)blockIdx.x);
        if ((MK_DUP >> 1) & 1) { pg8::EpiProj Ed{CKVN, CQ, KPE, U, out, (float*)(ws + WS_ML), g_kv, ROPE, (LAS float*)(ldsp + EX_OFF)};
            pg8::gemm_phase<pg8::EpiProj, pg8::StaticOrder, true, true>(ldsp + RING_OFF, g, S, Ed); GRID_BAR(); }
        pg8::EpiProj E{CKVN, CQ, KPE, U, out, SSQ_Q, g_kv, ROPE, (LAS float*)(ldsp + EX_OFF)};
        pg8::gemm_phase<pg8::EpiProj, pg8::StaticOrder, true, true>(ldsp + RING_OFF, g, S, E);
        if (BOTH(1)) GRID_BAR();
    }
    for (int rep_ = 0; rep_ < 1 + ((MK_DUP >> 2) & 1); ++rep_)
    if (IN(2)) {
        { pg8::Gemm g{CQ, Wq_t, T, NQ, QL}; pg8::StaticOrder S; S.init(T, NQ, G, (int)blockIdx.x);
          pg8::EpiQ E{Q, SSQ_Q, ROPE};
          pg8::gemm_phase<pg8::EpiQ, pg8::StaticOrder, true, true>(ldsp + RING_OFF, g, S, E); }
        { pg8::Gemm g{CKVN, Wkv_t, TP, NKV, KVL}; pg8::StaticOrder S; S.init(TP, NKV, G, (int)blockIdx.x);
          pg8::EpiBf16 E{KN, 512, 512, (size_t)(WS_V - WS_KN) / 2};
          pg8::gemm_phase<pg8::EpiBf16, pg8::StaticOrder, true, true>(ldsp + RING_OFF, g, S, E); }
        if (BOTH(2)) GRID_BAR();
    }
    for (int rep_ = 0; rep_ < 1 + ((MK_DUP >> 3) & 1); ++rep_)
    if (IN(3)) {
        PHASE_IDS();
        for (int p = vcu; p < 256; p += G) { const int bh = p >> 2, s = p & 3;
            att::prompt_unit(bh >> 3, bh & 7, 7 - s, Q, KN, KPE, V, OMLA, (char*)lds + RING_OFF);
            att::prompt_unit(bh >> 3, bh & 7, s, Q, KN, KPE, V, OMLA, (char*)lds + RING_OFF); }
        for (int p = vcu; p < 256; p += G) att::decode_unit(p >> 4, p & 15, Q, WUKn, cache_kv, cache_kr, CKVN, KPE, PART, ML, (att::lptr)(ldsp + RING_OFF));
        if (BOTH(3)) GRID_BAR();
    }
    for (int rep_ = 0; rep_ < 1 + ((MK_DUP >> 4) & 1); ++rep_)
    if (IN(4)) {
        PHASE_IDS();
        for (int p = vcu; p < 256; p += G) att::combine_item(p >> 4, p & 15, PART, ML, Wkv_t, OMLA, (att::lptr)(ldsp + RING_OFF));
        if (BOTH(4)) GRID_BAR();
    }
    for (int rep_ = 0; rep_ < 1 + ((MK_DUP >> 5) & 1); ++rep_)
    if (IN(5)) {
        PHASE_IDS();
        const att::lptr UH = (att::lptr)(ldsp + RING_OFF + att::M_UH); LAS float* WDW = (LAS float*)(ldsp + RING_OFF + att::M_WDW);
        __syncthreads();
        for (int i = tid; i < CW * CC / 4; i += NWAVES * 64) *(LAS f32x4*)(WDW + 4 * i) = *(const f32x4*)(w_dw + 4 * i);
        float bdw[8], gcn[8], bcn[8];
#pragma unroll
        for (int e = 0; e < 8; ++e) { bdw[e] = b_dw[8 * lane + e]; gcn[e] = g_cn[8 * lane + e]; bcn[e] = b_cn[8 * lane + e]; }
        for (int it = vcu; it < 512 + SBATCH; it += G) {
            __syncthreads();
            if (it < 512) { const int r0 = it * 32, b = r0 >> 11, s0 = r0 & (SEQ - 1);
                v4u tmp[8];
#pragma unroll
                for (int k = 0; k < 8; ++k) { const int i = tid + 512 * k, lr = (i >> 6) < 61 ? (i >> 6) : 61, ch = i & 63, s = s0 - CST + lr;
                    const v4u v = *(const v4u*)(U + ((size_t)b * SEQ + (s >= 0 ? s : 0)) * CC + ch * 8); tmp[k] = (s >= 0) ? v : (v4u){0u, 0u, 0u, 0u}; }
#pragma unroll
                for (int k = 0; k < 8; ++k) { const int i = tid + 512 * k; if (i < 62 * 64) *(LAS v4u*)(UH + (i >> 6) * 1024 + (i & 63) * 16) = tmp[k]; }
                __syncthreads();
                att::mix_rows<4>(UH, WDW, wave * 4, (size_t)r0 + wave * 4, bdw, gcn, bcn, OMLA, MIX, lane);
            } else { const int bs = it - 512;
                f32x4 ta[4], tc[4]; v4u tu[2];
#pragma unroll
                for (int k = 0; k < 4; ++k) { const int i = tid + 512 * k, lr = (i >> 6) < CST - 1 ? (i >> 6) : CST - 1, ch = i & 63; const float* sp = st_conv + ((size_t)bs * CST + lr) * CC + ch * 8;
                    ta[k] = *(const f32x4*)sp; tc[k] = *(const f32x4*)(sp + 4); }
#pragma unroll
                for (int k = 0; k < 2; ++k) { const int i = tid + 512 * k; tu[k] = *(const v4u*)(U + ((size_t)TP + bs * SSEQ + (i >> 6)) * CC + (i & 63) * 8); }
#pragma unroll
                for (int k = 0; k < 4; ++k) { const int i = tid + 512 * k; v4u v; v.x = pk2(ta[k].x, ta[k].y); v.y = pk2(ta[k].z, ta[k].w); v.z = pk2(tc[k].x, tc[k].y); v.w = pk2(tc[k].z, tc[k].w);
                    if (i < CST * 64) *(LAS v4u*)(UH + (i >> 6) * 1024 + (i & 63) * 16) = v; }
#pragma unroll
                for (int k = 0; k < 2; ++k) { const int i = tid + 512 * k; *(LAS v4u*)(UH + (CST + (i >> 6)) * 1024 + (i & 63) * 16) = tu[k]; }
                __syncthreads();
                att::mix_rows<2>(UH, WDW, wave * 2, (size_t)TP + bs * SSEQ + wave * 2, bdw, gcn, bcn, OMLA, MIX, lane);
            }
        }
        if (BOTH(5)) GRID_BAR();
    }
    if (IN(6)) {
        pg8::Gemm g{MIX, Wo_t, T, DM, DM}; pg8::PanelSplitOrder S; S.init(G, (int)blockIdx.x, DM, MT6);
        if ((MK_DUP >> 6) & 1) { pg8::PanelSplitOrder Sd; Sd.init(G, (int)blockIdx.x, DM, MT6, ((MK_DUP >> 15) & 1) == 0); pg8::EpiWo Ed{x_p, HB, (float*)(ws + WS_ML), (float*)(ws + WS_SLAB6), MT6, (MK_DUP >> 12) & 7};
            pg8::gemm_phase<pg8::EpiWo, pg8::PanelSplitOrder, true, true>(ldsp + RING_OFF, g, Sd, Ed); GRID_BAR(); }
        pg8::EpiWo E{x_p, HB, SSQ_H, (float*)(ws + WS_SLAB6), MT6, 0};
        pg8::gemm_phase<pg8::EpiWo, pg8::PanelSplitOrder, true, true>(ldsp + RING_OFF, g, S, E);
        if (BOTH(6)) GRID_BAR();
    }
    if (IN(7)) {
        PHASE_IDS();
        for (int r = gw; r < TS; r += NGW) { const GAS f32x4* xr = (const GAS f32x4*)(x_s + (size_t)r * DM) + lane; f32x4 v[4]; float s = 0.f;
#pragma unroll
            for (int j = 0; j < 4; ++j) v[j] = xr[64 * j];
            for (int sl = 0; sl < DM / 64 / MT6; ++sl) { const GAS f32x4* sr = (const GAS f32x4*)((const float*)(ws + WS_SLAB6) + ((size_t)sl * 256 + r) * DM) + lane;
#pragma unroll
                for (int j = 0; j < 4; ++j) v[j] += sr[64 * j]; }
            GAS unsigned long long* o8 = (GAS unsigned long long*)(HB + ((size_t)TP + r) * DM) + lane;
#pragma unroll
            for (int j = 0; j < 4; ++j) { s += (v[j].x * v[j].x + v[j].y * v[j].y) + (v[j].z * v[j].z + v[j].w * v[j].w); o8[64 * j] = (unsigned long long)pk2(v[j].x, v[j].y) | ((unsigned long long)pk2(v[j].z, v[j].w) << 32); }
            s = att::wave_sum(s); if (lane == 0) SSQ_H[TP + r] = s; }
        if (BOTH(7)) GRID_BAR();
    }
    for (int rep_ = 0; rep_ < 1 + ((MK_DUP >> 8) & 1); ++rep_)
    if (IN(8)) {
        pg8::Gemm g{HB, Wgu_t, T, NGU, DM}; pg8::StaticOrder S; S.init(T, NGU, G, (int)blockIdx.x);
        pg8::EpiGU E{ACT, SSQ_H};
        pg8::gemm_phase<pg8::EpiGU, pg8::StaticOrder, true, true>(ldsp + RING_OFF, g, S, E);
        if (BOTH(8)) GRID_BAR();
    }
    if (IN(9)) {
        pg8::Gemm g{ACT, Wd_t, T, DM, DFF}; pg8::PanelSplitOrder S; S.init(G, (int)blockIdx.x, DFF, MT8);
        if ((MK_DUP >> 9) & 1) { pg8::PanelSplitOrder Sd; Sd.init(G, (int)blockIdx.x, DFF, MT8, ((MK_DUP >> 15) & 1) == 0); pg8::EpiDown Ed{(bf16*)(ws + WS_H2), HB, (float*)(ws + WS_SLAB8), MT8};
            pg8::gemm_phase<pg8::EpiDown, pg8::PanelSplitOrder, true, true>(ldsp + RING_OFF, g, Sd, Ed); GRID_BAR(); }
        pg8::EpiDown E{(bf16*)(ws + WS_H2), HB, (float*)(ws + WS_SLAB8), MT8};
        pg8::gemm_phase<pg8::EpiDown, pg8::PanelSplitOrder, true, true>(ldsp + RING_OFF, g, S, E);
        if (BOTH(9)) GRID_BAR();
    }
    if (IN(10)) {
        PHASE_IDS();
        bf16* H2 = (bf16*)(ws + WS_H2);
        if ((MK_DUP >> 10) & 1) { for (int m = gw; m < T; m += NGW) rms_row(nullptr, g_final, nullptr, (float*)(ws + WS_XN) + (size_t)m * DM, lane, m >= TP ? (const float*)(ws + WS_SLAB8) + (size_t)(m - TP) * DM : nullptr, DFF / 64 / MT8, m >= TP ? HB + (size_t)m * DM : H2 + (size_t)m * DM); GRID_BAR(); }
        for (int m = gw; m < T; m += NGW) rms_row(nullptr, g_final, nullptr, Y + (size_t)m * DM, lane, m >= TP ? (const float*)(ws + WS_SLAB8) + (size_t)(m - TP) * DM : nullptr, DFF / 64 / MT8, m >= TP ? HB + (size_t)m * DM : H2 + (size_t)m * DM);
    }
#undef IN
#undef BOTH
}

extern "C" void kernel_launch(void* const* d_in, const int* in_sizes, int n_in, void* d_out, int out_size, void* d_ws, size_t ws_size, hipStream_t stream) {
    static int grid = 0;
    if (grid == 0) {
        if (n_in != 24 || in_sizes[0] != TP * DM || (size_t)out_size != O_END || ws_size < WS_END) { fprintf(stderr, "kernel_launch: shape mismatch (n_in %d, in0 %d, out %d, ws %zu); nothing launched\n", n_in, n_in > 0 ? in_sizes[0] : -1, out_size, ws_size); grid = -1; return; }
        int dev = 0, cus = 0, per_cu = 0;
        if (hipGetDevice(&dev) != hipSuccess || hipDeviceGetAttribute(&cus, hipDeviceAttributeMultiprocessorCount, dev) != hipSuccess) { fprintf(stderr, "kernel_launch: device query failed\n"); grid = -1; return; }
        if (hipFuncSetAttribute((const void*)mk_fwd, hipFuncAttributeMaxDynamicSharedMemorySize, LDS_BYTES) != hipSuccess) { fprintf(stderr, "kernel_launch: hipFuncSetAttribute failed\n"); grid = -1; return; }
        if (hipOccupancyMaxActiveBlocksPerMultiprocessor(&per_cu, (const void*)mk_fwd, NWAVES * 64, LDS_BYTES) != hipSuccess || per_cu < 1) { fprintf(stderr, "kernel_launch: occupancy query says %d workgroups per CU; nothing launched\n", per_cu); (void)hipGetLastError(); grid = -1; return; }
        grid = cus;
    }
    if (grid < 0) return;
    if (hipMemsetAsync((char*)d_ws + WS_CTL, 0, CTL_ZERO_BYTES, stream) != hipSuccess) { fprintf(stderr, "kernel_launch: hipMemsetAsync failed\n"); return; }
    Args a{};
    for (int i = 0; i < 24; ++i) a.in[i] = (const float*)d_in[i];
    a.out = (float*)d_out; a.ws = (unsigned char*)d_ws;
    for (int li = 0; li < N_LAUNCHES; ++li) {
        a.ph_lo = (N_LAUNCHES == NPHASE) ? li : 0; a.ph_hi = (N_LAUNCHES == NPHASE) ? li + 1 : NPHASE;
        hipLaunchKernelGGL(mk_fwd, dim3(grid), dim3(NWAVES * 64), LDS_BYTES, stream, a);
        const hipError_t le = hipPeekAtLastError();
        if (le != hipSuccess) { fprintf(stderr, "kernel_launch: launch %d failed: %s\n", li, hipGetErrorName(le)); break; }
    }
}
```

Before: 724.8 us.

## Fuse decode combine into conv mix, pipeline prompt attention, DPP wave sum

Several changes land together. The decode MLA value up-projection moves into decode_unit as MFMA on the partial outputs, shrinking PART from 256 to 64 floats per row. The separate combine phase and its grid barrier are removed, with the split-softmax combine now done inside the conv mix rows for sample tokens. Prompt attention gets a triple-buffered V slot and a software-pipelined loop for half the waves, so the softmax of tile t-1 overlaps the QK^T of tile t. The conv mix loop is restructured as a register-rotated sliding window, wave_sum uses DPP and permlane swaps instead of shuffles, and debug probe knobs are added to the GU epilogue. These trade extra LDS and register pressure for fewer barriers and less traffic.

```diff
diff --git a/kernel.hip b/kernel.hip
--- a/kernel.hip
+++ b/kernel.hip
@@ -230,8 +230,16 @@
 
 struct EpiGU {
     static constexpr bool PERM = true, AFTER_DRAIN = false, HAS_INIT = false;
-    bf16_t* ACT; const float* ssq_h;
+    bf16_t* ACT; const float* ssq_h; int probe;
     __device__ __forceinline__ void operator()(const f32x4 (&acc)[2][2][4][2], const Unit& u, int wr, int wc, int fr, int fq) const {
+        if (probe == 2) {
+#pragma unroll
+            for (int ai = 0; ai < 2; ++ai)
+#pragma unroll
+                for (int bj = 0; bj < 2; ++bj)
+#pragma unroll
+                    for (int m = 0; m < 4; ++m) asm volatile("" :: "v"(acc[ai][bj][m][0]), "v"(acc[ai][bj][m][1]));
+            return; }
         const int c0 = u.pn * HALF + wc * 32 + 8 * fq;
         float rr[2][4];
 #pragma unroll
@@ -244,7 +252,8 @@
             for (int m = 0; m < 4; ++m) { const size_t row = (size_t)u.pm * BM + ai * HALF + wr * 64 + m * 16 + fr;
                 const float r = rsqrtf(rr[ai][m] * (1.0f / DM) + EPS);
                 const f32x4 g0 = acc[ai][0][m][0] * r, g1 = acc[ai][0][m][1] * r, u0 = acc[ai][1][m][0] * r, u1 = acc[ai][1][m][1] * r;
-                *(u32x4*)(ACT + row * DFF + c0) = pack8(g0 * sigm4(g0) * u0, g1 * sigm4(g1) * u1); }
+                const u32x4 w = pack8(g0 * sigm4(g0) * u0, g1 * sigm4(g1) * u1);
+                if (probe != 3) *(u32x4*)(ACT + row * DFF + c0) = w; else asm volatile("" :: "v"(w)); }
     }
 };
 
@@ -429,14 +438,18 @@
 __device__ __forceinline__ unsigned cvtpk_s(float lo, float hi) { f32x2_t v = {lo, hi}; bf16x2_t b = __builtin_convertvector(v, bf16x2_t); return __builtin_bit_cast(unsigned, b); }
 __device__ __forceinline__ unsigned short f2bf(float f) { unsigned u = __builtin_bit_cast(unsigned, f); return (unsigned short)((u + 0x7fffu + ((u >> 16) & 1u)) >> 16); }
 __device__ __forceinline__ float wave_sum(float v) {
-#pragma unroll
-    for (int o = 1; o < 64; o <<= 1) v += __shfl_xor(v, o);
+    v += __builtin_bit_cast(float, __builtin_amdgcn_update_dpp(0, __builtin_bit_cast(int, v), 0xB1, 0xF, 0xF, true));
+    v += __builtin_bit_cast(float, __builtin_amdgcn_update_dpp(0, __builtin_bit_cast(int, v), 0x4E, 0xF, 0xF, true));
+    v += __builtin_bit_cast(float, __builtin_amdgcn_update_dpp(0, __builtin_bit_cast(int, v), 0x141, 0xF, 0xF, true));
+    v += __builtin_bit_cast(float, __builtin_amdgcn_update_dpp(0, __builtin_bit_cast(int, v), 0x140, 0xF, 0xF, true));
+    { auto r = __builtin_amdgcn_permlane16_swap(__float_as_uint(v), __float_as_uint(v), false, false); v = __uint_as_float(r[0]) + __uint_as_float(r[1]); }
+    { auto r = __builtin_amdgcn_permlane32_swap(__float_as_uint(v), __float_as_uint(v), false, false); v = __uint_as_float(r[0]) + __uint_as_float(r[1]); }
     return v;
 }
 #define WAIT_ALL_BAR() asm volatile("s_waitcnt vmcnt(0) lgkmcnt(0)\n\ts_barrier" ::: "memory")
 
-constexpr int KSLOT = 12288, VSLOT = 8192;
-constexpr int L_K = 0, L_V = 2 * KSLOT, L_WS = L_V + 2 * VSLOT, L_OST = L_WS + 8 * 256, L_END = L_OST + 8 * 4096;
+constexpr int KSLOT = 12288, VSLOT = 8192, NKS = 2, NVS = 3;
+constexpr int L_K = 0, L_V = NKS * KSLOT, L_WS = L_V + NVS * VSLOT, L_OST = L_WS + 8 * 256, L_END = L_OST + 8 * 4096;
 
 __device__ __forceinline__ void qkt6(f32x16& p0, f32x16& p1, const char* Kslot, const bf16x8* qr, int r32, int hi) {
     const char* kb = Kslot + hi * 1024 + r32 * 16;
@@ -483,44 +496,51 @@
     const bf16* psrc = KPE + (rowbase + lane) * RD + (wid & 3) * 8;
     const bf16* vsrc = V + (rowbase + 16 * (wid & 3) + (lane >> 2)) * 512 + h * 64 + (wid >> 2) * 32 + (lane & 3) * 8;
     const unsigned kdst = lds0 + L_K + wid * 1024, pdst = lds0 + L_K + (8 + (wid & 3)) * 1024, vdst = lds0 + L_V + wid * 1024;
-#define DMA_KV(t, sl) do { glds16(ksrc + (long)(t) * 64 * 512, (unsigned)__builtin_amdgcn_readfirstlane(kdst + (sl) * KSLOT)); \
-        if (wid < 4) glds16(psrc + (long)(t) * 64 * RD, (unsigned)__builtin_amdgcn_readfirstlane(pdst + (sl) * KSLOT)); \
-        glds16(vsrc + (long)(t) * 64 * 512, (unsigned)__builtin_amdgcn_readfirstlane(vdst + (sl) * VSLOT)); } while (0)
+#define DMA_KV(t, ks, vs) do { glds16(ksrc + (long)(t) * 64 * 512, (unsigned)__builtin_amdgcn_readfirstlane(kdst + (ks) * KSLOT)); \
+        if (wid < 4) glds16(psrc + (long)(t) * 64 * RD, (unsigned)__builtin_amdgcn_readfirstlane(pdst + (ks) * KSLOT)); \
+        glds16(vsrc + (long)(t) * 64 * 512, (unsigned)__builtin_amdgcn_readfirstlane(vdst + (vs) * VSLOT)); } while (0)
     const int vb0 = (int)(lds0 + L_V) + ((lane >> 4) & 1) * 32 + (lane & 3) * 8 + (4 * hi + ((lane & 15) >> 2)) * 64;
     const char* Kbase = shm + L_K;
     const int NT = 4 * qb + 4, nvis = 4 * qb + (wid >> 1) + 1;
-    DMA_KV(0, 0);
+    DMA_KV(0, 0, 0);
     bf16x8 qr[6];
 #pragma unroll
     for (int d0 = 0; d0 < 6; ++d0) qr[d0] = *reinterpret_cast<const bf16x8*>(&Qw[(long)r32 * NQ + d0 * 16 + hi * 8]);
     float m = -1e30f, l = 0.f; f32x16 o[2]; o[0] = f32x16{}; o[1] = f32x16{};
+    f32x16 p0, p1;
     WAIT_ALL_BAR();
-    for (int t = 0; t < NT; ++t) {
-        const int cur = t & 1;
-        if (t + 1 < NT) DMA_KV(t + 1, cur ^ 1);
-        if (t < nvis) {
-            f32x16 p0, p1;
-            qkt6(p0, p1, Kbase + cur * KSLOT, qr, r32, hi);
-            const float rm = rowmax(p0, p1);
-            const float mn = __builtin_fmaxf(m, rm); const float f = __builtin_amdgcn_exp2f(m - mn); m = mn;
-            float sacc = 0.f;
-#pragma unroll
-            for (int r = 0; r < 16; ++r) { p0[r] = __builtin_amdgcn_exp2f(p0[r] - mn); p1[r] = __builtin_amdgcn_exp2f(p1[r] - mn); sacc += p0[r] + p1[r]; }
-            l = l * f + sacc;
-            if (__any(f != 1.0f)) {
-                if (hi == 0) wsf[r32] = f;
-                asm volatile("s_waitcnt lgkmcnt(0)" ::: "memory");
-#pragma unroll
-                for (int r = 0; r < 16; ++r) { const float fr_ = wsf[crow(r, hi)]; o[0][r] *= fr_; o[1][r] *= fr_; }
-            }
-            u32x4 pw0 = {cvtpk_s(p0[0], p0[1]), cvtpk_s(p0[2], p0[3]), cvtpk_s(p0[4], p0[5]), cvtpk_s(p0[6], p0[7])};
-            u32x4 pw1 = {cvtpk_s(p0[8], p0[9]), cvtpk_s(p0[10], p0[11]), cvtpk_s(p0[12], p0[13]), cvtpk_s(p0[14], p0[15])};
-            u32x4 pw2 = {cvtpk_s(p1[0], p1[1]), cvtpk_s(p1[2], p1[3]), cvtpk_s(p1[4], p1[5]), cvtpk_s(p1[6], p1[7])};
-            u32x4 pw3 = {cvtpk_s(p1[8], p1[9]), cvtpk_s(p1[10], p1[11]), cvtpk_s(p1[12], p1[13]), cvtpk_s(p1[14], p1[15])};
-            pv(o, vb0 + cur * VSLOT, __builtin_bit_cast(bf16x8, pw0), __builtin_bit_cast(bf16x8, pw1), __builtin_bit_cast(bf16x8, pw2), __builtin_bit_cast(bf16x8, pw3));
-        }
-        WAIT_ALL_BAR();
-    }
+#define SM_PV(vs) do { const float rm = rowmax(p0, p1); \
+        const float mn = __builtin_fmaxf(m, rm); const float f = __builtin_amdgcn_exp2f(m - mn); m = mn; float sacc = 0.f; \
+        _Pragma("unroll") for (int r = 0; r < 16; ++r) { p0[r] = __builtin_amdgcn_exp2f(p0[r] - mn); p1[r] = __builtin_amdgcn_exp2f(p1[r] - mn); sacc += p0[r] + p1[r]; } \
+        l = l * f + sacc; \
+        if (__any(f != 1.0f)) { if (hi == 0) wsf[r32] = f; asm volatile("s_waitcnt lgkmcnt(0)" ::: "memory"); \
+            _Pragma("unroll") for (int r = 0; r < 16; ++r) { const float fr_ = wsf[crow(r, hi)]; o[0][r] *= fr_; o[1][r] *= fr_; } } \
+        const u32x4 pw0 = {cvtpk_s(p0[0], p0[1]), cvtpk_s(p0[2], p0[3]), cvtpk_s(p0[4], p0[5]), cvtpk_s(p0[6], p0[7])}; \
+        const u32x4 pw1 = {cvtpk_s(p0[8], p0[9]), cvtpk_s(p0[10], p0[11]), cvtpk_s(p0[12], p0[13]), cvtpk_s(p0[14], p0[15])}; \
+        const u32x4 pw2 = {cvtpk_s(p1[0], p1[1]), cvtpk_s(p1[2], p1[3]), cvtpk_s(p1[4], p1[5]), cvtpk_s(p1[6], p1[7])}; \
+        const u32x4 pw3 = {cvtpk_s(p1[8], p1[9]), cvtpk_s(p1[10], p1[11]), cvtpk_s(p1[12], p1[13]), cvtpk_s(p1[14], p1[15])}; \
+        pv(o, vb0 + (vs) * VSLOT, __builtin_bit_cast(bf16x8, pw0), __builtin_bit_cast(bf16x8, pw1), __builtin_bit_cast(bf16x8, pw2), __builtin_bit_cast(bf16x8, pw3)); } while (0)
+    int ks = 0, vs = 0, vsp = 0;
+    if (wid < 4) {
+        for (int t = 0; t < NT; ++t) {
+            const int vsn = (vs == NVS - 1) ? 0 : vs + 1;
+            if (t + 1 < NT) DMA_KV(t + 1, ks ^ 1, vsn);
+            if (t < nvis) { qkt6(p0, p1, Kbase + ks * KSLOT, qr, r32, hi); SM_PV(vs); }
+            WAIT_ALL_BAR();
+            ks ^= 1; vs = vsn;
+        }
+    } else {
+        for (int t = 0; t < NT; ++t) {
+            const int vsn = (vs == NVS - 1) ? 0 : vs + 1;
+            if (t + 1 < NT) DMA_KV(t + 1, ks ^ 1, vsn);
+            if (t >= 1 && t - 1 < nvis) SM_PV(vsp);
+            if (t < nvis) qkt6(p0, p1, Kbase + ks * KSLOT, qr, r32, hi);
+            WAIT_ALL_BAR();
+            ks ^= 1; vsp = vs; vs = vsn;
+        }
+        if (NT - 1 < nvis) SM_PV(vsp);
+    }
+#undef SM_PV
     { auto rr = __builtin_amdgcn_permlane32_swap(__float_as_uint(l), __float_as_uint(l), false, false); l = __uint_as_float(rr[0]) + __uint_as_float(rr[1]); }
     if (hi == 0) wsf[32 + r32] = l;
     asm volatile("s_waitcnt lgkmcnt(0)" ::: "memory");
@@ -542,7 +562,7 @@
 
 constexpr int DQS = 592, D_QL = 0, D_KT = 128 * DQS, D_END = D_KT + 64 * DQS;
 __device__ __forceinline__ void decode_unit(int b, int sp, const bf16* Q, const bf16* __restrict__ WUKn, const float* __restrict__ cache_kv, const float* __restrict__ cache_kr,
-                                            const bf16* __restrict__ CKVN, const bf16* __restrict__ KPE, float* PART, float* ML, lptr shm) {
+                                            const bf16* __restrict__ CKVN, const bf16* __restrict__ KPE, const bf16* __restrict__ Wkv_t, float* PART, float* ML, lptr shm) {
     int tid_ = threadIdx.x; asm volatile("" : "+v"(tid_)); const int tid = tid_, lane = tid & 63, fr = lane & 15, g = lane >> 4; const int w = __builtin_amdgcn_readfirstlane(tid >> 6);
     const lptr QLp = shm + D_QL, KTp = shm + D_KT;
     const float* kc = cache_kv + ((size_t)b * PAST + (size_t)sp * 256) * KVL; const float* kr = cache_kr + ((size_t)b * PAST + (size_t)sp * 256) * RD;
@@ -619,54 +639,50 @@
         __syncthreads();
     }
     l += __shfl_xor(l, 16); l += __shfl_xor(l, 32);
+    f32x4 y[4];
+#pragma unroll
+    for (int db = 0; db < 4; ++db) y[db] = (f32x4){0.f, 0.f, 0.f, 0.f};
+#pragma unroll
+    for (int ks = 0; ks < 8; ++ks) { const u32x4 ob = {cvtpk_s(o[2 * ks][0], o[2 * ks][1]), cvtpk_s(o[2 * ks][2], o[2 * ks][3]), cvtpk_s(o[2 * ks + 1][0], o[2 * ks + 1][1]), cvtpk_s(o[2 * ks + 1][2], o[2 * ks + 1][3])};
+#pragma unroll
+        for (int db = 0; db < 4; ++db) { const bf16* wrow = Wkv_t + (size_t)(512 + 64 * w + 16 * db + fr) * KVL + 32 * ks + 4 * g;
+            const u32x2 w0 = *(const u32x2*)wrow, w1 = *(const u32x2*)(wrow + 16); const u32x4 wa = {w0.x, w0.y, w1.x, w1.y};
+            y[db] = __builtin_amdgcn_mfma_f32_16x16x32_bf16(__builtin_bit_cast(bf16x8, wa), __builtin_bit_cast(bf16x8, ob), y[db], 0, 0, 0); } }
     const size_t prow = ((size_t)(b * 16 + sp) * 128 + 16 * w + fr);
 #pragma unroll
-    for (int cb = 0; cb < 16; ++cb) *(f32x4*)(PART + prow * 256 + 16 * cb + 4 * g) = o[cb];
+    for (int db = 0; db < 4; ++db) *(f32x4*)(PART + prow * 64 + 16 * db + 4 * g) = y[db];
     if (g == 0) { ML[prow * 2] = m; ML[prow * 2 + 1] = l; }
 #undef DEC_LOAD
 #undef DEC_STORE
 }
 
-__device__ __forceinline__ void combine_item(int b, int tok, const float* PART, const float* ML, const bf16* __restrict__ Wkv_t, bf16* OMLA, lptr shm) {
-    int tid_ = threadIdx.x; asm volatile("" : "+v"(tid_)); const int tid = tid_, lane = tid & 63; const int h = __builtin_amdgcn_readfirstlane(tid >> 6);
-    LAS float* OL = (LAS float*)shm;
-    float mv[16], lv[16], M = -1e30f;
-#pragma unroll
-    for (int s = 0; s < 16; ++s) { const size_t pr = ((size_t)(b * 16 + s) * 128 + 16 * h + tok); mv[s] = ML[pr * 2]; lv[s] = ML[pr * 2 + 1]; M = __builtin_fmaxf(M, mv[s]); }
-    f32x4 acc = {0.f, 0.f, 0.f, 0.f}; float L = 0.f;
-#pragma unroll
-    for (int s = 0; s < 16; ++s) { const size_t pr = ((size_t)(b * 16 + s) * 128 + 16 * h + tok); const float wgt = __builtin_amdgcn_exp2f(mv[s] - M);
-        L += wgt * lv[s]; acc += *(const f32x4*)(PART + pr * 256 + 4 * lane) * wgt; }
-    const float rl = 1.0f / L;
-    __syncthreads();
-    *(LAS f32x4*)(OL + h * 256 + 4 * lane) = acc * rl;
-    __syncthreads();
-    const bf16* wrow = Wkv_t + (size_t)(512 + h * 64 + lane) * KVL;
-    float sum = 0.f;
-#pragma unroll 4
-    for (int c8 = 0; c8 < 32; ++c8) { const u32x4 wv = *(const u32x4*)(wrow + c8 * 8); const f32x4 o0 = *(const LAS f32x4*)(OL + h * 256 + c8 * 8), o1 = *(const LAS f32x4*)(OL + h * 256 + c8 * 8 + 4);
-        sum += o0[0] * __uint_as_float(wv.x << 16) + o0[1] * __uint_as_float(wv.x & 0xffff0000u) + o0[2] * __uint_as_float(wv.y << 16) + o0[3] * __uint_as_float(wv.y & 0xffff0000u)
-             + o1[0] * __uint_as_float(wv.z << 16) + o1[1] * __uint_as_float(wv.z & 0xffff0000u) + o1[2] * __uint_as_float(wv.w << 16) + o1[3] * __uint_as_float(wv.w & 0xffff0000u); }
-    OMLA[((size_t)TP + b * SSEQ + tok) * 512 + h * 64 + lane] = f2bf(sum);
-}
-
 constexpr int M_UH = 0, M_WDW = 62 * 1024, M_END = M_WDW + 31 * 2048;
-template <int NR> __device__ __forceinline__ void mix_rows(lptr UH, const LAS float* WDW, int lrow0, size_t grow0, const float* bdw, const float* gcn, const float* bcn,
-                                                           const bf16* __restrict__ OMLA, bf16* MIX, int lane) {
+template <int NR, bool COMBINE> __device__ __forceinline__ void mix_rows(lptr UH, const LAS float* WDW, int lrow0, size_t grow0, const float* bdw, const float* gcn, const float* bcn,
+                                                           const bf16* __restrict__ OMLA, bf16* MIX, int lane, const float* PART = nullptr, const float* ML = nullptr) {
+    u32x4 om[NR];
+#pragma unroll
+    for (int r = 0; r < NR; ++r) om[r] = COMBINE ? (u32x4){0u, 0u, 0u, 0u} : *(const u32x4*)(OMLA + (grow0 + r) * 512 + 8 * lane);
     float acc[NR][8];
 #pragma unroll
     for (int r = 0; r < NR; ++r)
 #pragma unroll
         for (int e = 0; e < 8; ++e) acc[r][e] = bdw[e];
-#pragma unroll 4
-    for (int j = 0; j < CW; ++j) {
-        const f32x4 w0 = *(const LAS f32x4*)(WDW + j * 512 + 8 * lane), w1 = *(const LAS f32x4*)(WDW + j * 512 + 8 * lane + 4);
-#pragma unroll
-        for (int r = 0; r < NR; ++r) { const u32x4 uv = *(const LAS u32x4*)(UH + (lrow0 + r + j) * 1024 + 16 * lane);
-            acc[r][0] += __uint_as_float(uv.x << 16) * w0[0]; acc[r][1] += __uint_as_float(uv.x & 0xffff0000u) * w0[1];
-            acc[r][2] += __uint_as_float(uv.y << 16) * w0[2]; acc[r][3] += __uint_as_float(uv.y & 0xffff0000u) * w0[3];
-            acc[r][4] += __uint_as_float(uv.z << 16) * w1[0]; acc[r][5] += __uint_as_float(uv.z & 0xffff0000u) * w1[1];
-            acc[r][6] += __uint_as_float(uv.w << 16) * w1[2]; acc[r][7] += __uint_as_float(uv.w & 0xffff0000u) * w1[3]; }
+    f32x4 wl[NR][2];
+#pragma unroll
+    for (int r = 0; r < NR; ++r) { wl[r][0] = (f32x4){0.f, 0.f, 0.f, 0.f}; wl[r][1] = wl[r][0]; }
+#pragma unroll 1
+    for (int i0 = 0; i0 < NR + CW - 1; i0 += NR) {
+#pragma unroll
+        for (int ii = 0; ii < NR; ++ii) { const int i = i0 + ii; const int iw = i < CW ? i : CW - 1, iu = i < NR + CW - 1 ? i : NR + CW - 2;
+            const f32x4 wa_ = *(const LAS f32x4*)(WDW + iw * 512 + 8 * lane), wb_ = *(const LAS f32x4*)(WDW + iw * 512 + 8 * lane + 4);
+            const float keep = i < CW ? 1.0f : 0.0f; wl[ii][0] = wa_ * keep; wl[ii][1] = wb_ * keep;
+            const u32x4 uv = *(const LAS u32x4*)(UH + (lrow0 + iu) * 1024 + 16 * lane);
+            const float f0 = __uint_as_float(uv.x << 16), f1 = __uint_as_float(uv.x & 0xffff0000u), f2 = __uint_as_float(uv.y << 16), f3 = __uint_as_float(uv.y & 0xffff0000u),
+                        f4 = __uint_as_float(uv.z << 16), f5 = __uint_as_float(uv.z & 0xffff0000u), f6 = __uint_as_float(uv.w << 16), f7 = __uint_as_float(uv.w & 0xffff0000u);
+#pragma unroll
+            for (int r = 0; r < NR; ++r) { const f32x4 wa = wl[(ii - r + NR) % NR][0], wb = wl[(ii - r + NR) % NR][1];
+                acc[r][0] += f0 * wa[0]; acc[r][1] += f1 * wa[1]; acc[r][2] += f2 * wa[2]; acc[r][3] += f3 * wa[3];
+                acc[r][4] += f4 * wb[0]; acc[r][5] += f5 * wb[1]; acc[r][6] += f6 * wb[2]; acc[r][7] += f7 * wb[3]; } }
     }
 #pragma unroll
     for (int r = 0; r < NR; ++r) {
@@ -685,9 +701,23 @@
         const size_t row = grow0 + r;
         u32x4 ov; ov.x = cvtpk_s(acc[r][0] * r2, acc[r][1] * r2); ov.y = cvtpk_s(acc[r][2] * r2, acc[r][3] * r2); ov.z = cvtpk_s(acc[r][4] * r2, acc[r][5] * r2); ov.w = cvtpk_s(acc[r][6] * r2, acc[r][7] * r2);
         *(u32x4*)(MIX + row * DM + 512 + 8 * lane) = ov;
-        const u32x4 om = *(const u32x4*)(OMLA + row * 512 + 8 * lane);
-        float x[8] = {__uint_as_float(om.x << 16), __uint_as_float(om.x & 0xffff0000u), __uint_as_float(om.y << 16), __uint_as_float(om.y & 0xffff0000u),
-                      __uint_as_float(om.z << 16), __uint_as_float(om.z & 0xffff0000u), __uint_as_float(om.w << 16), __uint_as_float(om.w & 0xffff0000u)};
+        float x[8];
+        if constexpr (COMBINE) { const int srow = (int)(row - TP), bb = srow >> 4, tok = srow & 15, hh = lane >> 3, d0 = 8 * (lane & 7);
+            float mv[16], lv[16], M = -1e30f;
+#pragma unroll
+            for (int s2 = 0; s2 < 16; ++s2) { const size_t pr = ((size_t)(bb * 16 + s2) * 128 + 16 * hh + tok); mv[s2] = ML[pr * 2]; lv[s2] = ML[pr * 2 + 1]; M = __builtin_fmaxf(M, mv[s2]); }
+            f32x4 a0 = {0.f, 0.f, 0.f, 0.f}, a1 = a0; float L = 0.f;
+#pragma unroll
+            for (int sh = 0; sh < 2; ++sh) {
+#pragma unroll
+                for (int s3 = 0; s3 < 8; ++s3) { const int s2 = 8 * sh + s3; const size_t pr = ((size_t)(bb * 16 + s2) * 128 + 16 * hh + tok); const float wgt = __builtin_amdgcn_exp2f(mv[s2] - M);
+                    L += wgt * lv[s2]; a0 += *(const f32x4*)(PART + pr * 64 + d0) * wgt; a1 += *(const f32x4*)(PART + pr * 64 + d0 + 4) * wgt; }
+                asm volatile("" ::: "memory"); }
+            const float rl = 1.0f / L;
+            x[0] = a0[0] * rl; x[1] = a0[1] * rl; x[2] = a0[2] * rl; x[3] = a0[3] * rl; x[4] = a1[0] * rl; x[5] = a1[1] * rl; x[6] = a1[2] * rl; x[7] = a1[3] * rl;
+        } else { const u32x4 o4 = om[r];
+            x[0] = __uint_as_float(o4.x << 16); x[1] = __uint_as_float(o4.x & 0xffff0000u); x[2] = __uint_as_float(o4.y << 16); x[3] = __uint_as_float(o4.y & 0xffff0000u);
+            x[4] = __uint_as_float(o4.z << 16); x[5] = __uint_as_float(o4.z & 0xffff0000u); x[6] = __uint_as_float(o4.w << 16); x[7] = __uint_as_float(o4.w & 0xffff0000u); }
         float q3 = 0.f;
 #pragma unroll
         for (int e = 0; e < 8; ++e) q3 += x[e] * x[e];
@@ -938,38 +968,39 @@
     for (int rep_ = 0; rep_ < 1 + ((MK_DUP >> 3) & 1); ++rep_)
     if (IN(3)) {
         PHASE_IDS();
-        for (int p = vcu; p < 256; p += G) { const int bh = p >> 2, s = p & 3;
+        if (rep_ == 0 || ((MK_DUP >> 16) & 1) == 0) for (int p = vcu; p < 256; p += G) { const int bh = p >> 2, s = p & 3;
             att::prompt_unit(bh >> 3, bh & 7, 7 - s, Q, KN, KPE, V, OMLA, (char*)lds + RING_OFF);
             att::prompt_unit(bh >> 3, bh & 7, s, Q, KN, KPE, V, OMLA, (char*)lds + RING_OFF); }
-        for (int p = vcu; p < 256; p += G) att::decode_unit(p >> 4, p & 15, Q, WUKn, cache_kv, cache_kr, CKVN, KPE, PART, ML, (att::lptr)(ldsp + RING_OFF));
-        if (BOTH(3)) GRID_BAR();
-    }
-    for (int rep_ = 0; rep_ < 1 + ((MK_DUP >> 4) & 1); ++rep_)
-    if (IN(4)) {
-        PHASE_IDS();
-        for (int p = vcu; p < 256; p += G) att::combine_item(p >> 4, p & 15, PART, ML, Wkv_t, OMLA, (att::lptr)(ldsp + RING_OFF));
-        if (BOTH(4)) GRID_BAR();
+        if (rep_ == 0 || ((MK_DUP >> 17) & 1) == 0) for (int p = vcu; p < 256; p += G) att::decode_unit(p >> 4, p & 15, Q, WUKn, cache_kv, cache_kr, CKVN, KPE, Wkv_t, PART, ML, (att::lptr)(ldsp + RING_OFF));
+        if (IN(3) && IN(5)) GRID_BAR();
     }
     for (int rep_ = 0; rep_ < 1 + ((MK_DUP >> 5) & 1); ++rep_)
     if (IN(5)) {
         PHASE_IDS();
         const att::lptr UH = (att::lptr)(ldsp + RING_OFF + att::M_UH); LAS float* WDW = (LAS float*)(ldsp + RING_OFF + att::M_WDW);
         __syncthreads();
-        for (int i = tid; i < CW * CC / 4; i += NWAVES * 64) *(LAS f32x4*)(WDW + 4 * i) = *(const f32x4*)(w_dw + 4 * i);
+        { f32x4 tw[8];
+#pragma unroll
+          for (int k = 0; k < 8; ++k) { const int i = tid + 512 * k; tw[k] = *(const f32x4*)(w_dw + 4 * (i < CW * CC / 4 ? i : 0)); }
+#pragma unroll
+          for (int k = 0; k < 8; ++k) { const int i = tid + 512 * k; if (i < CW * CC / 4) *(LAS f32x4*)(WDW + 4 * i) = tw[k]; } }
         float bdw[8], gcn[8], bcn[8];
 #pragma unroll
         for (int e = 0; e < 8; ++e) { bdw[e] = b_dw[8 * lane + e]; gcn[e] = g_cn[8 * lane + e]; bcn[e] = b_cn[8 * lane + e]; }
-        for (int it = vcu; it < 512 + SBATCH; it += G) {
+        const bool prun = (rep_ == 0) && ((MK_DUP >> 5) & 1);
+        const bool p_nofill = prun && ((MK_DUP >> 22) & 1), p_nocomp = prun && ((MK_DUP >> 23) & 1);
+        for (int it = (prun && ((MK_DUP >> 19) & 1)) ? vcu + 512 : vcu; it < ((prun && ((MK_DUP >> 18) & 1)) ? 512 : 512 + SBATCH); it += G) {
             __syncthreads();
             if (it < 512) { const int r0 = it * 32, b = r0 >> 11, s0 = r0 & (SEQ - 1);
                 v4u tmp[8];
+                if (!p_nofill) {
 #pragma unroll
                 for (int k = 0; k < 8; ++k) { const int i = tid + 512 * k, lr = (i >> 6) < 61 ? (i >> 6) : 61, ch = i & 63, s = s0 - CST + lr;
-                    const v4u v = *(const v4u*)(U + ((size_t)b * SEQ + (s >= 0 ? s : 0)) * CC + ch * 8); tmp[k] = (s >= 0) ? v : (v4u){0u, 0u, 0u, 0u}; }
-#pragma unroll
-                for (int k = 0; k < 8; ++k) { const int i = tid + 512 * k; if (i < 62 * 64) *(LAS v4u*)(UH + (i >> 6) * 1024 + (i & 63) * 16) = tmp[k]; }
+                    const v4u v = *(const v4u*)(U + ((size_t)b * SEQ + (s >= 0 ? s : 0)) * CC + ch * 8); tmp[k] = (s >= 0) ? v : (v4u){0u, 0u, 0u, 0u}; } }
+#pragma unroll
+                for (int k = 0; k < 8; ++k) { const int i = tid + 512 * k; if (i < 62 * 64 && !p_nofill) *(LAS v4u*)(UH + (i >> 6) * 1024 + (i & 63) * 16) = tmp[k]; }
                 __syncthreads();
-                att::mix_rows<4>(UH, WDW, wave * 4, (size_t)r0 + wave * 4, bdw, gcn, bcn, OMLA, MIX, lane);
+                if (!p_nocomp) att::mix_rows<4, false>(UH, WDW, wave * 4, (size_t)r0 + wave * 4, bdw, gcn, bcn, OMLA, MIX, lane);
             } else { const int bs = it - 512;
                 f32x4 ta[4], tc[4]; v4u tu[2];
 #pragma unroll
@@ -983,7 +1014,8 @@
 #pragma unroll
                 for (int k = 0; k < 2; ++k) { const int i = tid + 512 * k; *(LAS v4u*)(UH + (CST + (i >> 6)) * 1024 + (i & 63) * 16) = tu[k]; }
                 __syncthreads();
-                att::mix_rows<2>(UH, WDW, wave * 2, (size_t)TP + bs * SSEQ + wave * 2, bdw, gcn, bcn, OMLA, MIX, lane);
+                if (prun && ((MK_DUP >> 21) & 1)) att::mix_rows<2, false>(UH, WDW, wave * 2, (size_t)TP + bs * SSEQ + wave * 2, bdw, gcn, bcn, OMLA, MIX, lane);
+                else att::mix_rows<2, true>(UH, WDW, wave * 2, (size_t)TP + bs * SSEQ + wave * 2, bdw, gcn, bcn, OMLA, MIX, lane, PART, ML);
             }
         }
         if (BOTH(5)) GRID_BAR();
@@ -1010,10 +1042,11 @@
             s = att::wave_sum(s); if (lane == 0) SSQ_H[TP + r] = s; }
         if (BOTH(7)) GRID_BAR();
     }
-    for (int rep_ = 0; rep_ < 1 + ((MK_DUP >> 8) & 1); ++rep_)
     if (IN(8)) {
         pg8::Gemm g{HB, Wgu_t, T, NGU, DM}; pg8::StaticOrder S; S.init(T, NGU, G, (int)blockIdx.x);
-        pg8::EpiGU E{ACT, SSQ_H};
+        if ((MK_DUP >> 8) & 1) { pg8::EpiGU Ed{ACT, SSQ_H, (MK_DUP >> 12) & 7};
+            pg8::gemm_phase<pg8::EpiGU, pg8::StaticOrder, true, true>(ldsp + RING_OFF, g, S, Ed); GRID_BAR(); }
+        pg8::EpiGU E{ACT, SSQ_H, 0};
         pg8::gemm_phase<pg8::EpiGU, pg8::StaticOrder, true, true>(ldsp + RING_OFF, g, S, E);
         if (BOTH(8)) GRID_BAR();
     }
```

New measurement: 709.0 us. 1.02x faster.
